# Performance work log

Measured on AMD Instinct MI355X. Metric: run time of the kernel, lower is better.

Reference implementation:

```python
"""Hybrid decoder trunk: 2 layers (interleaved + parallel token mixers) with causal conv gated MLP channel mixers.

Layer 0 (even): RMSNorm -> one combined input projection whose columns are split between an RG-LRU
channel group (Griffin recurrent branch + GeLU gate branch) and a multi-head latent attention head group
(DeepSeek-V3 style: low-rank q / kv latents plus a decoupled rotary key) -> outputs concatenated -> one
output projection -> residual add.  Layer 1 (odd): RMSNorm -> one combined input projection to mLSTM
q/k/v/output-gate/input-gate/forget-gate -> chunkwise mLSTM matrix memory -> per-head RMSNorm -> output
gate -> output projection -> residual add.  Every layer is followed by RMSNorm -> up projection -> width-3
causal depthwise conv over positions -> SiLU-gated product -> down projection -> residual add.  Final RMSNorm.

Inputs: x (BATCH, SEQ, D_MODEL) float32, positions (BATCH, SEQ) int32, plus weights.
Output: (BATCH, SEQ, D_MODEL).
"""
import jax, jax.numpy as jnp
from jax import lax

D_MODEL = 1024
BATCH = 1
SEQ = 16384
DEPTH = 2

N_EVEN = (DEPTH + 1) // 2
N_ODD = DEPTH // 2

LRU_WIDTH = 512
LRU_BLOCKS = 8
LRU_BLOCK = LRU_WIDTH // LRU_BLOCKS
LRU_CONV = 4
LRU_C = 8.0

MLA_HEADS = 8
Q_LORA = 256
KV_LORA = 128
QK_NOPE = 64
QK_ROPE = 32
V_HEAD = 64
ROPE_THETA = 10000.0
Q_BLOCK = 128

EVEN_IN = 2 * LRU_WIDTH + Q_LORA + KV_LORA + QK_ROPE
EVEN_MIX = LRU_WIDTH + MLA_HEADS * V_HEAD

M_HEADS = 4
M_QK = 128
M_V = 256
M_CHUNK = 64
GATE_CAP = 15.0
ODD_IN = 2 * M_HEADS * M_QK + 2 * M_HEADS * M_V + 2 * M_HEADS
ODD_MIX = M_HEADS * M_V

D_FF = 2816
FFN_CONV = 3
EPS = 1e-6


def rms_norm(x, g):
    xf = x.astype(jnp.float32)
    y = xf * lax.rsqrt(jnp.mean(xf * xf, axis=-1, keepdims=True) + EPS)
    return (y * g.astype(jnp.float32)).astype(x.dtype)


def causal_dwconv(x, w, b):
    k = w.shape[0]
    s = x.shape[1]
    xp = jnp.pad(x, ((0, 0), (k - 1, 0), (0, 0)))
    y = b
    for j in range(k):
        y = y + xp[:, j:j + s] * w[j]
    return y


def rope_cos_sin(positions):
    half = QK_ROPE // 2
    inv_freq = ROPE_THETA ** (-jnp.arange(half, dtype=jnp.float32) / half)
    ang = positions.astype(jnp.float32)[..., None] * inv_freq
    return jnp.cos(ang), jnp.sin(ang)


def apply_rope(x, cos, sin):
    x1, x2 = jnp.split(x.astype(jnp.float32), 2, axis=-1)
    return jnp.concatenate([x1 * cos - x2 * sin, x2 * cos + x1 * sin], axis=-1).astype(x.dtype)


def rg_lru(xr, gate, conv_w, conv_b, w_a, b_a, w_x, b_x, lam):
    bsz, s, _ = xr.shape
    xc = causal_dwconv(xr, conv_w, conv_b).astype(jnp.float32)
    xb = xc.reshape(bsz, s, LRU_BLOCKS, LRU_BLOCK)
    r = jax.nn.sigmoid(jnp.einsum("bsgi,gij->bsgj", xb, w_a.astype(jnp.float32)) + b_a).reshape(bsz, s, LRU_WIDTH)
    i = jax.nn.sigmoid(jnp.einsum("bsgi,gij->bsgj", xb, w_x.astype(jnp.float32)) + b_x).reshape(bsz, s, LRU_WIDTH)
    log_a = -LRU_C * r * jax.nn.softplus(-lam.astype(jnp.float32))
    a = jnp.exp(log_a)
    u = jnp.sqrt(-jnp.expm1(2.0 * log_a)) * (i * xc)

    def combine(left, right):
        a1, b1 = left
        a2, b2 = right
        return a1 * a2, a2 * b1 + b2

    _, h = lax.associative_scan(combine, (a, u), axis=1)
    return (h * jax.nn.gelu(gate.astype(jnp.float32))).astype(xr.dtype)


def causal_attention(q, k, v):
    bsz, s, h, dq = q.shape
    nb = s // Q_BLOCK
    qb = jnp.moveaxis(q.reshape(bsz, nb, Q_BLOCK, h, dq), 1, 0)
    key_idx = jnp.arange(s)
    neg = jnp.finfo(jnp.float32).min

    def one_block(args):
        blk, qi = args
        sc = jnp.einsum("bqhd,bkhd->bhqk", qi, k).astype(jnp.float32)
        q_idx = blk * Q_BLOCK + jnp.arange(Q_BLOCK)
        sc = jnp.where(key_idx[None, :] <= q_idx[:, None], sc, neg)
        p = jax.nn.softmax(sc, axis=-1).astype(v.dtype)
        return jnp.einsum("bhqk,bkhd->bqhd", p, v)

    out = lax.map(one_block, (jnp.arange(nb), qb))
    return jnp.moveaxis(out, 0, 1).reshape(bsz, s, h, v.shape[-1])


def mla(q_lat, kv_lat, k_rope, positions, q_norm_g, w_qb, kv_norm_g, w_kvb):
    bsz, s, _ = q_lat.shape
    q = (rms_norm(q_lat, q_norm_g) @ w_qb).reshape(bsz, s, MLA_HEADS, QK_NOPE + QK_ROPE)
    kv = (rms_norm(kv_lat, kv_norm_g) @ w_kvb).reshape(bsz, s, MLA_HEADS, QK_NOPE + V_HEAD)
    k_nope, v = kv[..., :QK_NOPE], kv[..., QK_NOPE:]
    cos, sin = rope_cos_sin(positions)
    q_pe = apply_rope(q[..., QK_NOPE:], cos[:, :, None, :], sin[:, :, None, :])
    k_pe = apply_rope(k_rope, cos, sin)
    scale = (QK_NOPE + QK_ROPE) ** -0.5
    q_full = jnp.concatenate([q[..., :QK_NOPE], q_pe], axis=-1) * scale
    k_full = jnp.concatenate([k_nope, jnp.broadcast_to(k_pe[:, :, None, :], (bsz, s, MLA_HEADS, QK_ROPE))], axis=-1)
    out = causal_attention(q_full, k_full, v)
    return out.reshape(bsz, s, MLA_HEADS * V_HEAD)


def even_mixer(h, positions, w_in, lru_conv_w, lru_conv_b, lru_w_a, lru_b_a, lru_w_x, lru_b_x, lru_lambda,
               q_norm_g, w_qb, kv_norm_g, w_kvb, w_out):
    z = h @ w_in
    c1 = LRU_WIDTH
    c2 = 2 * LRU_WIDTH
    c3 = c2 + Q_LORA
    c4 = c3 + KV_LORA
    xr, gate, q_lat, kv_lat, k_rope = jnp.split(z, [c1, c2, c3, c4], axis=-1)
    y_lru = rg_lru(xr, gate, lru_conv_w, lru_conv_b, lru_w_a, lru_b_a, lru_w_x, lru_b_x, lru_lambda)
    y_mla = mla(q_lat, kv_lat, k_rope, positions, q_norm_g, w_qb, kv_norm_g, w_kvb)
    return jnp.concatenate([y_lru, y_mla.astype(y_lru.dtype)], axis=-1) @ w_out


def chunk_view(t, nc):
    bsz, s, h = t.shape[:3]
    t = t.reshape(bsz, nc, M_CHUNK, h, *t.shape[3:])
    return jnp.moveaxis(t, (1, 3), (0, 2))


def mlstm(q, k, v, i_pre, f_pre):
    bsz, s, h, dk = q.shape
    dv = v.shape[-1]
    nc = s // M_CHUNK
    q = q * dk ** -0.5
    log_f = jax.nn.log_sigmoid(f_pre)
    causal = jnp.tril(jnp.ones((M_CHUNK, M_CHUNK), dtype=bool))

    def step(carry, inp):
        c_st, n_st, m_st = carry
        qc, kc, vc, ic, fc = inp
        b = jnp.cumsum(fc, axis=-1)
        d = jnp.where(causal, b[..., :, None] - b[..., None, :] + ic[..., None, :], -jnp.inf)
        inter = b + m_st[..., None]
        m_t = jnp.maximum(inter, jnp.max(d, axis=-1))
        w = jnp.exp(d - m_t[..., None])
        g = jnp.exp(inter - m_t)
        sc = jnp.einsum("bhtd,bhsd->bhts", qc, kc) * w
        num = g[..., None] * jnp.einsum("bhtd,bhde->bhte", qc, c_st) + jnp.einsum("bhts,bhse->bhte", sc, vc)
        den = g * jnp.einsum("bhtd,bhd->bht", qc, n_st) + jnp.sum(sc, axis=-1)
        h_out = num / jnp.maximum(jnp.abs(den), jnp.exp(-m_t))[..., None]
        b_last = b[..., -1]
        w_end = b_last[..., None] - b + ic
        m_new = jnp.maximum(b_last + m_st, jnp.max(w_end, axis=-1))
        g_end = jnp.exp(b_last + m_st - m_new)
        w_s = jnp.exp(w_end - m_new[..., None])
        c_new = g_end[..., None, None] * c_st + jnp.einsum("bhs,bhsd,bhse->bhde", w_s, kc, vc)
        n_new = g_end[..., None] * n_st + jnp.einsum("bhs,bhsd->bhd", w_s, kc)
        return (c_new, n_new, m_new), h_out

    init = (jnp.zeros((bsz, h, dk, dv), jnp.float32), jnp.zeros((bsz, h, dk), jnp.float32),
            jnp.zeros((bsz, h), jnp.float32))
    xs = (chunk_view(q, nc), chunk_view(k, nc), chunk_view(v, nc), chunk_view(i_pre, nc), chunk_view(log_f, nc))
    _, hs = lax.scan(step, init, xs)
    return jnp.moveaxis(hs, (0, 2), (1, 3)).reshape(bsz, s, h, dv)


def soft_cap(t):
    return GATE_CAP * jnp.tanh(t / GATE_CAP)


def odd_mixer(h, w_in, b_igate, b_fgate, out_norm_g, w_out):
    bsz, s, _ = h.shape
    z = (h @ w_in).astype(jnp.float32)
    c1 = M_HEADS * M_QK
    c2 = 2 * c1
    c3 = c2 + M_HEADS * M_V
    c4 = c3 + M_HEADS * M_V
    c5 = c4 + M_HEADS
    q, k, v, o, ig, fg = jnp.split(z, [c1, c2, c3, c4, c5], axis=-1)
    ig = soft_cap(ig + b_igate.astype(jnp.float32))
    fg = soft_cap(fg + b_fgate.astype(jnp.float32))
    hh = mlstm(q.reshape(bsz, s, M_HEADS, M_QK), k.reshape(bsz, s, M_HEADS, M_QK),
               v.reshape(bsz, s, M_HEADS, M_V), ig, fg)
    hh = hh * lax.rsqrt(jnp.mean(hh * hh, axis=-1, keepdims=True) + EPS)
    y = hh.reshape(bsz, s, ODD_MIX) * out_norm_g.astype(jnp.float32) * jax.nn.sigmoid(o)
    return y.astype(h.dtype) @ w_out


def conv_ffn(h, w_up, conv_w, conv_b, w_down):
    u = causal_dwconv(h @ w_up, conv_w, conv_b)
    g, val = jnp.split(u, 2, axis=-1)
    return (jax.nn.silu(g) * val) @ w_down


def setup_inputs(seed: int = 0) -> dict:
    key = jax.random.key(seed)
    ks = iter(jax.random.split(key, 40))

    def w(shape, fan_in):
        return jax.random.normal(next(ks), shape, jnp.float32) * fan_in ** -0.5

    def gain(shape):
        return 1.0 + 0.05 * jax.random.normal(next(ks), shape, jnp.float32)

    def bias(shape, scale=0.02):
        return scale * jax.random.normal(next(ks), shape, jnp.float32)

    x = jax.random.normal(next(ks), (BATCH, SEQ, D_MODEL), jnp.float32)
    positions = jnp.broadcast_to(jnp.arange(SEQ, dtype=jnp.int32)[None, :], (BATCH, SEQ))
    a_init = jax.random.uniform(next(ks), (N_EVEN, LRU_WIDTH), jnp.float32, minval=0.9, maxval=0.999)
    lru_lambda = jnp.log(a_init) - jnp.log1p(-a_init)
    return {
        "x": x,
        "positions": positions,
        "e_norm_g": gain((N_EVEN, D_MODEL)),
        "e_w_in": w((N_EVEN, D_MODEL, EVEN_IN), D_MODEL),
        "e_lru_conv_w": w((N_EVEN, LRU_CONV, LRU_WIDTH), LRU_CONV),
        "e_lru_conv_b": bias((N_EVEN, LRU_WIDTH)),
        "e_lru_w_a": w((N_EVEN, LRU_BLOCKS, LRU_BLOCK, LRU_BLOCK), LRU_BLOCK),
        "e_lru_b_a": bias((N_EVEN, LRU_BLOCKS, LRU_BLOCK)),
        "e_lru_w_x": w((N_EVEN, LRU_BLOCKS, LRU_BLOCK, LRU_BLOCK), LRU_BLOCK),
        "e_lru_b_x": bias((N_EVEN, LRU_BLOCKS, LRU_BLOCK)),
        "e_lru_lambda": lru_lambda,
        "e_q_norm_g": gain((N_EVEN, Q_LORA)),
        "e_w_qb": w((N_EVEN, Q_LORA, MLA_HEADS * (QK_NOPE + QK_ROPE)), Q_LORA),
        "e_kv_norm_g": gain((N_EVEN, KV_LORA)),
        "e_w_kvb": w((N_EVEN, KV_LORA, MLA_HEADS * (QK_NOPE + V_HEAD)), KV_LORA),
        "e_w_out": w((N_EVEN, EVEN_MIX, D_MODEL), EVEN_MIX),
        "o_norm_g": gain((N_ODD, D_MODEL)),
        "o_w_in": w((N_ODD, D_MODEL, ODD_IN), D_MODEL),
        "o_b_igate": bias((N_ODD, M_HEADS), 0.1),
        "o_b_fgate": 3.0 + 3.0 * jax.random.uniform(next(ks), (N_ODD, M_HEADS), jnp.float32),
        "o_out_norm_g": gain((N_ODD, ODD_MIX)),
        "o_w_out": w((N_ODD, ODD_MIX, D_MODEL), ODD_MIX),
        "f_norm_g": gain((DEPTH, D_MODEL)),
        "f_w_up": w((DEPTH, D_MODEL, 2 * D_FF), D_MODEL),
        "f_conv_w": w((DEPTH, FFN_CONV, 2 * D_FF), FFN_CONV),
        "f_conv_b": bias((DEPTH, 2 * D_FF)),
        "f_w_down": w((DEPTH, D_FF, D_MODEL), D_FF),
        "final_norm_g": gain((D_MODEL,)),
    }


def reference(x, positions, e_norm_g, e_w_in, e_lru_conv_w, e_lru_conv_b, e_lru_w_a, e_lru_b_a, e_lru_w_x,
              e_lru_b_x, e_lru_lambda, e_q_norm_g, e_w_qb, e_kv_norm_g, e_w_kvb, e_w_out, o_norm_g, o_w_in,
              o_b_igate, o_b_fgate, o_out_norm_g, o_w_out, f_norm_g, f_w_up, f_conv_w, f_conv_b, f_w_down,
              final_norm_g):
    h = x
    for layer in range(DEPTH):
        j = layer // 2
        if layer % 2 == 0:
            h = h + even_mixer(rms_norm(h, e_norm_g[j]), positions, e_w_in[j], e_lru_conv_w[j], e_lru_conv_b[j],
                               e_lru_w_a[j], e_lru_b_a[j], e_lru_w_x[j], e_lru_b_x[j], e_lru_lambda[j],
                               e_q_norm_g[j], e_w_qb[j], e_kv_norm_g[j], e_w_kvb[j], e_w_out[j])
        else:
            h = h + odd_mixer(rms_norm(h, o_norm_g[j]), o_w_in[j], o_b_igate[j], o_b_fgate[j],
                              o_out_norm_g[j], o_w_out[j])
        h = h + conv_ffn(rms_norm(h, f_norm_g[layer]), f_w_up[layer], f_conv_w[layer], f_conv_b[layer],
                         f_w_down[layer])
    return rms_norm(h, final_norm_g)
```

## Files before the change

kernel.hip:

```cpp
#include <hip/hip_runtime.h>
#include <hip/hip_cooperative_groups.h>
#include <cstdio>
#include <cstdint>
namespace cg = cooperative_groups;

typedef unsigned short bf16_t;
typedef short bf16x8 __attribute__((ext_vector_type(8)));
typedef short s16x4 __attribute__((ext_vector_type(4)));
typedef float f32x2 __attribute__((ext_vector_type(2)));
typedef float f32x4 __attribute__((ext_vector_type(4)));
typedef float f32x16 __attribute__((ext_vector_type(16)));
typedef unsigned u32x2 __attribute__((ext_vector_type(2)));
typedef unsigned u32x4 __attribute__((ext_vector_type(4)));
typedef __bf16 bf16x2_t __attribute__((ext_vector_type(2)));
#define LAS __attribute__((address_space(3)))
#define DI __device__ __forceinline__

constexpr int S = 16384;
constexpr float EPS = 1e-6f;
constexpr float LOG2E = 1.4426950408889634f;

constexpr size_t O_W1T = 0;
constexpr size_t O_WQT = O_W1T + (size_t)1536 * 1024 * 2;
constexpr size_t O_WKT = O_WQT + (size_t)768 * 256 * 2;
constexpr size_t O_WVT = O_WKT + (size_t)512 * 256 * 2;
constexpr size_t O_WRIT = O_WVT + (size_t)512 * 256 * 2;
constexpr size_t O_WO1T = O_WRIT + (size_t)1024 * 512 * 2;
constexpr size_t O_WUPT = O_WO1T + (size_t)1024 * 1024 * 2;
constexpr size_t SZ_WUPT = (size_t)5632 * 1024 * 2;
constexpr size_t O_WDNT = O_WUPT + 2 * SZ_WUPT;
constexpr size_t SZ_WDNT = (size_t)1024 * 2816 * 2;
constexpr size_t O_WOINT = O_WDNT + 2 * SZ_WDNT;
constexpr size_t O_WO2T = O_WOINT + (size_t)3072 * 1024 * 2;
constexpr size_t O_ROWSS = O_WO2T + (size_t)1024 * 1024 * 2;
constexpr size_t O_RSQ = O_ROWSS + (size_t)5 * S * 4;
constexpr size_t O_RSKV = O_RSQ + (size_t)S * 4;
constexpr size_t O_CSTAB = O_RSKV + (size_t)S * 4;
constexpr size_t O_CHA = O_CSTAB + (size_t)S * 32 * 4;
constexpr size_t O_CHH = O_CHA + (size_t)256 * 512 * 4;
constexpr size_t O_GB = O_CHH + (size_t)256 * 512 * 4;
constexpr size_t O_GE = O_GB + (size_t)4 * S * 4;
constexpr size_t O_GPM = O_GE + (size_t)4 * S * 4;
constexpr size_t O_BL = O_GPM + (size_t)4 * S * 4;
constexpr size_t O_ML = O_BL + 4096;
constexpr size_t O_MST = O_ML + 4096;
constexpr size_t O_NST = O_MST + 4096;
constexpr size_t O_BAR = O_NST + (size_t)256 * 4 * 128 * 4;
constexpr size_t BAR_BYTES = 16384;
constexpr size_t O_XB = O_BAR + BAR_BYTES;
constexpr size_t XB_ROWS = 16648;
constexpr size_t O_ARENA = O_XB + XB_ROWS * 2048;
constexpr size_t O_Z = O_ARENA;
constexpr size_t O_XC = O_Z + (size_t)S * 1536 * 2;
constexpr size_t O_QB = O_XC + (size_t)S * 512 * 2;
constexpr size_t O_KB = O_QB + (size_t)8 * S * 96 * 2;
constexpr size_t O_VT = O_KB + (size_t)8 * S * 96 * 2;
constexpr size_t O_MIX = O_VT + (size_t)512 * S * 2;
constexpr size_t O_END0 = O_MIX + (size_t)S * 1024 * 2;
constexpr size_t O_ACT = O_ARENA;
constexpr size_t O_RI = O_XB;
constexpr size_t O_CST = O_XB;
constexpr size_t O_QOK = O_CST + (size_t)256 * 4 * 256 * 128 * 2;
constexpr size_t O_KVT = O_QOK + (size_t)S * 2048 * 2;
constexpr size_t O_END1 = O_KVT + (size_t)1536 * S * 2;
constexpr size_t WS_NEED = (O_END0 > O_END1 ? O_END0 : O_END1);
static_assert(WS_NEED <= (size_t)268435456, "workspace");
static_assert(O_QOK >= O_ARENA, "QOK must not overlap XB");
static_assert(O_ACT + (size_t)(S + 240) * 2816 * 2 <= (size_t)268435456, "act");

constexpr int LDS_BYTES = 147456;

struct Args {
    const float* in[28];
    float* out;
    unsigned char* ws;
    int pad; int pad2;
};

struct ArgP { const __attribute__((address_space(4))) Args* p;
    DI const float* in(int i) const { return p->in[i]; } DI float* out() const { return p->out; } DI unsigned char* ws() const { return p->ws; } };
DI unsigned pk2(float lo, float hi) { f32x2 v = {lo, hi}; bf16x2_t b = __builtin_convertvector(v, bf16x2_t); return __builtin_bit_cast(unsigned, b); }
DI bf16_t f2bf(float f) { return (bf16_t)(pk2(f, 0.f) & 0xffffu); }
DI int ltid(int wv) { asm volatile("" : "+s"(wv)); int l = __builtin_amdgcn_mbcnt_hi(~0u, __builtin_amdgcn_mbcnt_lo(~0u, 0u)); return wv * 64 + l; }
DI int lbid() { int t = blockIdx.x; asm volatile("" : "+s"(t)); return t; }
DI float bf2f(bf16_t b) { return __uint_as_float(((unsigned)b) << 16); }
DI float bflo(unsigned u) { return __uint_as_float(u << 16); }
DI float bfhi(unsigned u) { return __uint_as_float(u & 0xffff0000u); }
DI float wave_sum(float v) {
#pragma unroll
    for (int o = 1; o < 64; o <<= 1) v += __shfl_xor(v, o);
    return v;
}
DI float fexp(float x) { return __builtin_amdgcn_exp2f(x * LOG2E); }
DI float sigmoidf_(float x) { return __builtin_amdgcn_rcpf(1.f + fexp(-x)); }
DI int crow(int r, int hi) { return (r & 3) + 8 * (r >> 2) + 4 * hi; }
DI float rs_from_ss(float ss) { return rsqrtf(ss * (1.f / 1024.f) + EPS); }

namespace pg8 {
constexpr int BM = 256, BK = 64, HALF = 128, HTB = HALF * BK * 2, STAGE_BYTES = 8 * HTB, NXCD = 8, WGM = 8;
DI int lds_byte(int r, int c) { const int st = (r >> 4) * 2 + (c >> 5), rr = r & 15, cc = c & 31, ob = rr * 64 + cc * 2; return st * 1024 + (ob ^ (((ob >> 9) & 1) << 5)); }
DI void stage_rc(int b, int& R, int& C) { const int st = b / 1024, sb = b % 1024, swz = sb ^ (((sb >> 9) & 1) << 5); R = (st >> 1) * 16 + swz / 64; C = (st & 1) * 32 + (swz % 64) / 2; }
DI int perm32(int rho) { const int n = rho >> 4, i = rho & 15; return 8 * (i >> 2) + 4 * n + (i & 3); }
struct Unit { int pm, pn; };
struct StaticOrder {
    int nM, nN, nwg, G, c;
    DI void init(int nM_, int nN_, int G_, int c_) { nM = nM_; nN = nN_; nwg = nM * nN; G = G_; c = c_; }
    DI bool next(int i, Unit& u) const {
        const long L = (long)i * G + c; if (L >= nwg) return false;
        int wgid = (int)L; { const int q = nwg / NXCD, r = nwg % NXCD, xcd = wgid % NXCD, off = wgid / NXCD; wgid = (xcd < r ? xcd * (q + 1) : r * (q + 1) + (xcd - r) * q) + off; }
        const int nig = WGM * nN, gid = wgid / nig, fm = gid * WGM, gsz = (nM - fm) < WGM ? (nM - fm) : WGM;
        u.pm = fm + ((wgid % nig) % gsz); u.pn = (wgid % nig) / gsz; return true;
    }
};

template <bool AMAP, class Epi>
DI void gemm_phase(int wv, LAS unsigned char* lds, const bf16_t* A, int lda, const bf16_t* Bt, int ldb, int K_, int nM, int nN, const Epi& E, int rot = 0) {
    int K = K_; asm volatile("" : "+s"(K));
    const int tid = ltid(wv), wid = __builtin_amdgcn_readfirstlane(tid >> 6), lane = tid & 63, wr = wid >> 2, wc = wid & 3, fr = lane & 15, fq = lane >> 4;
    const int nt = K / BK;
    StaticOrder SO; { int c_ = lbid() - rot; if (c_ < 0) c_ += (int)gridDim.x; SO.init(nM, nN, (int)gridDim.x, c_); }
    unsigned voffA[2], voffB[2];
#pragma unroll
    for (int i = 0; i < 2; ++i) { int R, C; stage_rc(tid * 16 + i * 8192, R, C); const int Rb = (R & ~31) + perm32(R & 31);
        const int Ra = AMAP ? (62 * (R >> 6) + (R & 63) - 2) : R;
        voffA[i] = (unsigned)((Ra + (AMAP ? 2 : 0)) * lda + C) * 2u; voffB[i] = (unsigned)(Rb * ldb + C) * 2u; }
    const size_t kstep = (size_t)(BK * 2);
    const size_t hstepA = (size_t)(AMAP ? 124 : 128) * lda * 2, hstepB = (size_t)HALF * ldb * 2;
    const size_t tstepA = 2 * hstepA, tstepB = 2 * hstepB;
    const unsigned ldsw = (unsigned)wid * 1024u;
    const int aoff = lds_byte(wr * 64 + fr, fq * 8), boff = lds_byte(wc * 32 + fr, fq * 8);
#define PG8_SA(b, h) (((b) * 2 + (h)) * HTB)
#define PG8_SB(b, h) ((4 + (b) * 2 + (h)) * HTB)
#define PG8_STAGE(bufoff, gbase, voff) do { _Pragma("unroll") for (int _i = 0; _i < 2; ++_i) \
        __builtin_amdgcn_global_load_lds((const unsigned*)((const char*)(gbase) + (voff)[_i]), (LAS unsigned*)(lds + (bufoff) + ldsw + _i * 8192), 16, 0, 0); } while (0)
#define PG8_LDA(dst, b, h) do { _Pragma("unroll") for (int m = 0; m < 4; ++m) _Pragma("unroll") for (int k = 0; k < 2; ++k) dst[m][k] = *(const LAS bf16x8*)(lds + PG8_SA(b, h) + aoff + m * 2048 + k * 1024); } while (0)
#define PG8_LDB(dst, b, h) do { _Pragma("unroll") for (int n = 0; n < 2; ++n) _Pragma("unroll") for (int k = 0; k < 2; ++k) dst[n][k] = *(const LAS bf16x8*)(lds + PG8_SB(b, h) + boff + n * 2048 + k * 1024); } while (0)
#define PG8_MMA(ai, bj, At, Bt_) do { __builtin_amdgcn_s_setprio(1); _Pragma("unroll") for (int m = 0; m < 4; ++m) _Pragma("unroll") for (int n = 0; n < 2; ++n) _Pragma("unroll") for (int k = 0; k < 2; ++k) \
        acc[ai][bj][m][n] = __builtin_amdgcn_mfma_f32_16x16x32_bf16(Bt_[n][k], At[m][k], acc[ai][bj][m][n], 0, 0, 0); __builtin_amdgcn_s_setprio(0); } while (0)
#define PG8_WAIT_V(n) asm volatile("s_waitcnt vmcnt(" #n ")" ::: "memory")
#define PG8_WAIT_L(n) asm volatile("s_waitcnt lgkmcnt(" #n ")" ::: "memory")
#define PG8_BAR __builtin_amdgcn_s_barrier()
#define PG8_SCHED __builtin_amdgcn_sched_barrier(0)
    if (AMAP) A -= 2 * lda;
    Unit cur, nxt; int ui = 0;
    if (!SO.next(0, cur)) return;
    f32x4 acc[2][2][4][2];
#pragma unroll
    for (int a = 0; a < 2; ++a)
#pragma unroll
        for (int b = 0; b < 2; ++b)
#pragma unroll
            for (int m = 0; m < 4; ++m)
#pragma unroll
                for (int n = 0; n < 2; ++n) acc[a][b][m][n] = (f32x4){0.f, 0.f, 0.f, 0.f};
    bf16x8 At[4][2], B0[2][2], B1[2][2];
    const char* cA = (const char*)A + (size_t)cur.pm * tstepA; const char* cB = (const char*)Bt + (size_t)cur.pn * tstepB;
    PG8_STAGE(PG8_SB(0, 0), cB, voffB); PG8_STAGE(PG8_SA(0, 0), cA, voffA); PG8_STAGE(PG8_SB(0, 1), cB + hstepB, voffB); PG8_STAGE(PG8_SA(0, 1), cA + hstepA, voffA);
    if (wr == 1) PG8_BAR;
    PG8_WAIT_V(4); PG8_BAR;
    PG8_STAGE(PG8_SB(1, 0), cB + kstep, voffB); PG8_STAGE(PG8_SA(1, 0), cA + kstep, voffA); PG8_STAGE(PG8_SB(1, 1), cB + hstepB + kstep, voffB);
    PG8_WAIT_V(6); PG8_BAR;
    for (;;) {
        const bool has_next = SO.next(ui + 1, nxt);
        const char* nA = has_next ? (const char*)A + (size_t)nxt.pm * tstepA : cA; const char* nB = has_next ? (const char*)Bt + (size_t)nxt.pn * tstepB : cB;
        for (int t = 0; t < nt; t += 2) {
            const bool last = (t == nt - 2);
            const char* a1 = cA + (size_t)(t + 1) * kstep;
            const char* a2 = last ? nA : cA + (size_t)(t + 2) * kstep; const char* b2 = last ? nB : cB + (size_t)(t + 2) * kstep;
            const char* a3 = a2 + kstep; const char* b3 = b2 + kstep;
            PG8_LDB(B0, 0, 0); PG8_SCHED; PG8_LDA(At, 0, 0); PG8_STAGE(PG8_SA(1, 1), a1 + hstepA, voffA);
            PG8_WAIT_L(8); PG8_BAR; PG8_WAIT_L(0); PG8_MMA(0, 0, At, B0); PG8_BAR; PG8_SCHED;
            PG8_LDB(B1, 0, 1); PG8_STAGE(PG8_SB(0, 0), b2, voffB);
            PG8_BAR; PG8_WAIT_L(0); PG8_MMA(0, 1, At, B1); PG8_BAR;
            PG8_LDA(At, 0, 1); PG8_STAGE(PG8_SA(0, 0), a2, voffA);
            PG8_BAR; PG8_WAIT_L(0); PG8_MMA(1, 0, At, B0); PG8_BAR; PG8_SCHED;
            PG8_STAGE(PG8_SB(0, 1), b2 + hstepB, voffB);
            PG8_WAIT_V(6); PG8_BAR; PG8_MMA(1, 1, At, B1); PG8_BAR;
            PG8_LDB(B0, 1, 0); PG8_SCHED; PG8_LDA(At, 1, 0); PG8_STAGE(PG8_SA(0, 1), a2 + hstepA, voffA);
            PG8_WAIT_L(8); PG8_BAR; PG8_WAIT_L(0); PG8_MMA(0, 0, At, B0); PG8_BAR; PG8_SCHED;
            PG8_LDB(B1, 1, 1); PG8_STAGE(PG8_SB(1, 0), b3, voffB);
            PG8_BAR; PG8_WAIT_L(0); PG8_MMA(0, 1, At, B1); PG8_BAR;
            PG8_LDA(At, 1, 1); PG8_STAGE(PG8_SA(1, 0), a3, voffA);
            PG8_BAR; PG8_WAIT_L(0); PG8_MMA(1, 0, At, B0); PG8_BAR; PG8_SCHED;
            PG8_STAGE(PG8_SB(1, 1), b3 + hstepB, voffB);
            PG8_WAIT_V(6); PG8_BAR; PG8_MMA(1, 1, At, B1); PG8_BAR;
        }
        E(acc, cur, wr, wc, fr, fq);
        if (!has_next) break;
#pragma unroll
        for (int a = 0; a < 2; ++a)
#pragma unroll
            for (int b = 0; b < 2; ++b)
#pragma unroll
                for (int m = 0; m < 4; ++m)
#pragma unroll
                    for (int n = 0; n < 2; ++n) acc[a][b][m][n] = (f32x4){0.f, 0.f, 0.f, 0.f};
        cur = nxt; cA = nA; cB = nB; ++ui;
    }
    PG8_WAIT_V(0);
    if (wr == 0) PG8_BAR;
    PG8_BAR;
#undef PG8_SA
#undef PG8_SB
#undef PG8_STAGE
#undef PG8_LDA
#undef PG8_LDB
#undef PG8_MMA
#undef PG8_WAIT_V
#undef PG8_WAIT_L
#undef PG8_BAR
#undef PG8_SCHED
}
}
using pg8::Unit;
typedef f32x4 AccT[2][2][4][2];

template <int SMODE> struct EpiRowBf16 {
    bf16_t* O; int ldc; const float* sc;
    DI void operator()(const AccT& acc, const Unit& u, int wr, int wc, int fr, int fq) const {
        const int row0 = u.pm * 256 + wr * 64 + fr, col0 = u.pn * 256 + wc * 32 + 8 * fq;
#pragma unroll
        for (int ai = 0; ai < 2; ++ai)
#pragma unroll
            for (int m = 0; m < 4; ++m) { const int row = row0 + ai * 128 + m * 16;
                float s = 1.f; if (SMODE == 1) s = rs_from_ss(sc[row]); if (SMODE == 2) s = sc[row];
                bf16_t* rowp = O + (size_t)row * ldc + col0;
#pragma unroll
                for (int bj = 0; bj < 2; ++bj) { const f32x4 v0 = acc[ai][bj][m][0] * s, v1 = acc[ai][bj][m][1] * s;
                    u32x4 w; w.x = pk2(v0[0], v0[1]); w.y = pk2(v0[2], v0[3]); w.z = pk2(v1[0], v1[1]); w.w = pk2(v1[2], v1[3]);
                    *(u32x4*)(rowp + bj * 128) = w; } }
    }
};
template <int SMODE> struct EpiColBf16 {
    bf16_t* O; int ldc; const float* sc;
    DI void operator()(const AccT& acc, const Unit& u, int wr, int wc, int fr, int fq) const {
        const int row0 = u.pm * 256 + wr * 64 + fr, col0 = u.pn * 256 + wc * 32 + 8 * fq;
#pragma unroll
        for (int bj = 0; bj < 2; ++bj) { float s[8];
#pragma unroll
            for (int j = 0; j < 8; ++j) { const float x = sc[col0 + bj * 128 + j]; s[j] = (SMODE == 1) ? rs_from_ss(x) : x; }
#pragma unroll
            for (int ai = 0; ai < 2; ++ai)
#pragma unroll
                for (int m = 0; m < 4; ++m) { const int row = row0 + ai * 128 + m * 16; const f32x4 v0 = acc[ai][bj][m][0], v1 = acc[ai][bj][m][1];
                    u32x4 w; w.x = pk2(v0[0] * s[0], v0[1] * s[1]); w.y = pk2(v0[2] * s[2], v0[3] * s[3]); w.z = pk2(v1[0] * s[4], v1[1] * s[5]); w.w = pk2(v1[2] * s[6], v1[3] * s[7]);
                    *(u32x4*)(O + (size_t)row * ldc + col0 + bj * 128) = w; } }
    }
};
struct EpiQ {
    bf16_t* QB; const float* rsq; const float* cstab;
    DI void operator()(const AccT& acc, const Unit& u, int wr, int wc, int fr, int fq) const {
        const int row0 = u.pm * 256 + wr * 64 + fr, col0 = u.pn * 256 + wc * 32 + 8 * fq;
        const float QS = 0.10206207261596577f * LOG2E;
#pragma unroll
        for (int ai = 0; ai < 2; ++ai)
#pragma unroll
            for (int m = 0; m < 4; ++m) { const int t = row0 + ai * 128 + m * 16; const float s = rsq[t] * QS;
#pragma unroll
                for (int bj = 0; bj < 2; ++bj) { const int c = col0 + bj * 128, h = c / 96, d = c - h * 96;
                    f32x4 v0 = acc[ai][bj][m][0] * s, v1 = acc[ai][bj][m][1] * s;
                    if (d >= 64) { const int i0 = (d - 64) >> 1; const f32x4 cs0 = *(const f32x4*)(cstab + (size_t)t * 32 + 2 * i0), cs1 = *(const f32x4*)(cstab + (size_t)t * 32 + 2 * i0 + 4);
                        f32x4 a, b;
                        a[0] = v0[0] * cs0[0] - v0[1] * cs0[1]; a[1] = v0[1] * cs0[0] + v0[0] * cs0[1];
                        a[2] = v0[2] * cs0[2] - v0[3] * cs0[3]; a[3] = v0[3] * cs0[2] + v0[2] * cs0[3];
                        b[0] = v1[0] * cs1[0] - v1[1] * cs1[1]; b[1] = v1[1] * cs1[0] + v1[0] * cs1[1];
                        b[2] = v1[2] * cs1[2] - v1[3] * cs1[3]; b[3] = v1[3] * cs1[2] + v1[2] * cs1[3];
                        v0 = a; v1 = b; }
                    u32x4 w; w.x = pk2(v0[0], v0[1]); w.y = pk2(v0[2], v0[3]); w.z = pk2(v1[0], v1[1]); w.w = pk2(v1[2], v1[3]);
                    *(u32x4*)(QB + ((size_t)h * S + t) * 96 + d) = w; } }
    }
};
struct EpiK {
    bf16_t* KB; const float* rskv;
    DI void operator()(const AccT& acc, const Unit& u, int wr, int wc, int fr, int fq) const {
        const int row0 = u.pm * 256 + wr * 64 + fr, col0 = u.pn * 256 + wc * 32 + 8 * fq;
#pragma unroll
        for (int ai = 0; ai < 2; ++ai)
#pragma unroll
            for (int m = 0; m < 4; ++m) { const int t = row0 + ai * 128 + m * 16; const float s = rskv[t];
#pragma unroll
                for (int bj = 0; bj < 2; ++bj) { const int c = col0 + bj * 128, h = c >> 6, d = c & 63;
                    const f32x4 v0 = acc[ai][bj][m][0] * s, v1 = acc[ai][bj][m][1] * s;
                    u32x4 w; w.x = pk2(v0[0], v0[1]); w.y = pk2(v0[2], v0[3]); w.z = pk2(v1[0], v1[1]); w.w = pk2(v1[2], v1[3]);
                    *(u32x4*)(KB + ((size_t)h * S + t) * 96 + d) = w; } }
    }
};
struct EpiRes {
    const float* res; float* HF; bf16_t* XB; float* rowss; int dry;
    DI void operator()(const AccT& acc, const Unit& u, int wr, int wc, int fr, int fq) const {
        const int row0 = u.pm * 256 + wr * 64 + fr, col0 = u.pn * 256 + wc * 32 + 8 * fq;
#pragma unroll
        for (int ai = 0; ai < 2; ++ai)
#pragma unroll
            for (int m = 0; m < 4; ++m) { const int t = row0 + ai * 128 + m * 16; float ss = 0.f;
#pragma unroll
                for (int bj = 0; bj < 2; ++bj) { const size_t o = (size_t)t * 1024 + col0 + bj * 128;
                    const f32x4 r0 = *(const f32x4*)(res + o), r1 = *(const f32x4*)(res + o + 4);
                    const f32x4 v0 = acc[ai][bj][m][0] + r0, v1 = acc[ai][bj][m][1] + r1;
                    if (!dry) { *(f32x4*)(HF + o) = v0; *(f32x4*)(HF + o + 4) = v1; }
                    u32x4 w; w.x = pk2(v0[0], v0[1]); w.y = pk2(v0[2], v0[3]); w.z = pk2(v1[0], v1[1]); w.w = pk2(v1[2], v1[3]);
                    if (!dry) *(u32x4*)(XB + o) = w;
                    ss += v0[0] * v0[0] + v0[1] * v0[1] + v0[2] * v0[2] + v0[3] * v0[3] + v1[0] * v1[0] + v1[1] * v1[1] + v1[2] * v1[2] + v1[3] * v1[3]; }
                ss += __shfl_xor(ss, 16); ss += __shfl_xor(ss, 32);
                if (fq == 0 && !dry) atomicAdd(rowss + t, ss); }
    }
};
DI float dpp_prev1(float cur, float prevm) {
    const int o = __builtin_amdgcn_update_dpp(0, __builtin_bit_cast(int, prevm), 0x121, 0xf, 0xf, false);
    return __builtin_bit_cast(float, __builtin_amdgcn_update_dpp(o, __builtin_bit_cast(int, cur), 0x111, 0xf, 0xf, false));
}
DI float dpp_prev2(float cur, float prevm) {
    const int o = __builtin_amdgcn_update_dpp(0, __builtin_bit_cast(int, prevm), 0x122, 0xf, 0xf, false);
    return __builtin_bit_cast(float, __builtin_amdgcn_update_dpp(o, __builtin_bit_cast(int, cur), 0x112, 0xf, 0xf, false));
}
struct EpiUp {
    bf16_t* ACT; const float* rowss; const float* cw; const float* cb; LAS unsigned char* plds;
    DI void operator()(const AccT& acc, const Unit& u, int wr, int wc, int fr, int fq) const {
        const int cl = u.pn * 128 + wc * 32 + 8 * fq;
        LAS float* P = (LAS float*)(plds + (wr * 4 + wc) * 1024);
        { const int lane = fq * 16 + fr, kind = lane >> 3, c4 = 4 * (lane & 7), k3 = kind & 3;
          const float* src = (k3 == 0 ? cb : cw + (k3 - 1) * 5632) + (kind >= 4 ? 2816 : 0) + u.pn * 128 + wc * 32 + c4;
          *(LAS f32x4*)(P + kind * 32 + c4) = *(const f32x4*)src; }
#pragma unroll
        for (int ai = 0; ai < 2; ++ai) {
            const int tok0 = u.pm * 248 + 62 * (2 * ai + wr) - 2 + fr;
            float rs[4];
#pragma unroll
            for (int m = 0; m < 4; ++m) { const int t = tok0 + 16 * m; const int tc = t < 0 ? 0 : (t >= S ? S - 1 : t); const float r = rs_from_ss(rowss[tc]); rs[m] = t < 0 ? 0.f : r; }
            const int row0 = fr < 2 ? (S + 236 + fr) : tok0;
#pragma unroll
            for (int n = 0; n < 2; ++n) {
                const int lc = 8 * fq + 4 * n;
                unsigned wpk[4][2];
#pragma unroll
                for (int jp = 0; jp < 2; ++jp) {
                    const f32x2 bg = *(const LAS f32x2*)(P + lc + 2 * jp), g0 = *(const LAS f32x2*)(P + 32 + lc + 2 * jp), g1 = *(const LAS f32x2*)(P + 64 + lc + 2 * jp), g2 = *(const LAS f32x2*)(P + 96 + lc + 2 * jp);
                    const f32x2 bv = *(const LAS f32x2*)(P + 128 + lc + 2 * jp), v0 = *(const LAS f32x2*)(P + 160 + lc + 2 * jp), v1 = *(const LAS f32x2*)(P + 192 + lc + 2 * jp), v2 = *(const LAS f32x2*)(P + 224 + lc + 2 * jp);
                    f32x2 G[4], V[4];
#pragma unroll
                    for (int m = 0; m < 4; ++m) { G[m] = (f32x2){acc[ai][0][m][n][2 * jp], acc[ai][0][m][n][2 * jp + 1]} * rs[m]; V[m] = (f32x2){acc[ai][1][m][n][2 * jp], acc[ai][1][m][n][2 * jp + 1]} * rs[m]; }
#pragma unroll
                    for (int m = 0; m < 4; ++m) {
                        const f32x2 zz = {0.f, 0.f}; const f32x2 Gp = m ? G[m - 1] : zz, Vp = m ? V[m - 1] : zz;
                        const f32x2 gp1 = {dpp_prev1(G[m].x, Gp.x), dpp_prev1(G[m].y, Gp.y)}, gp2 = {dpp_prev2(G[m].x, Gp.x), dpp_prev2(G[m].y, Gp.y)};
                        const f32x2 vp1 = {dpp_prev1(V[m].x, Vp.x), dpp_prev1(V[m].y, Vp.y)}, vp2 = {dpp_prev2(V[m].x, Vp.x), dpp_prev2(V[m].y, Vp.y)};
                        const f32x2 gc = bg + g0 * gp2 + g1 * gp1 + g2 * G[m];
                        const f32x2 vc = bv + v0 * vp2 + v1 * vp1 + v2 * V[m];
                        const f32x2 xe = gc * (-LOG2E);
                        f32x2 dn = {__builtin_amdgcn_exp2f(xe.x), __builtin_amdgcn_exp2f(xe.y)}; dn = dn + 1.0f;
                        const f32x2 rc = {__builtin_amdgcn_rcpf(dn.x), __builtin_amdgcn_rcpf(dn.y)};
                        const f32x2 rr = gc * rc * vc;
                        wpk[m][jp] = pk2(rr.x, rr.y); }
                }
#pragma unroll
                for (int m = 0; m < 4; ++m) { const int row = m ? tok0 + 16 * m : row0;
                    *(u32x2*)(ACT + (size_t)row * 2816 + cl + 4 * n) = (u32x2){wpk[m][0], wpk[m][1]}; }
                __builtin_amdgcn_sched_barrier(0);
            }
        }
    }
};

template <class F> DI void tr_items(const F& f, int Kdst, int Nrows, bf16_t* WT, LAS float* scr, int gw, int NGW, int lane, int& cum) {
    const int nblk = Nrows / 32, nitems = (Kdst / 64) * nblk;
    int first = (gw - cum) % NGW; if (first < 0) first += NGW; cum = (cum + nitems) % NGW;
    for (int item = first; item < nitems; item += NGW) {
        const int kb = item / nblk, nb = item % nblk, k0 = 64 * kb, n0 = 32 * nb;
        float tv[32];
#pragma unroll
        for (int i = 0; i < 32; ++i) tv[i] = f(k0 + 2 * i + (lane >> 5), n0 + (lane & 31));
#pragma unroll
        for (int i = 0; i < 32; ++i) scr[(2 * i + (lane >> 5)) * 33 + (lane & 31)] = tv[i];
        asm volatile("s_waitcnt lgkmcnt(0)" ::: "memory");
        const int c = lane & 7;
#pragma unroll
        for (int j = 0; j < 4; ++j) { const int n = (lane >> 3) + 8 * j; const LAS float* s = scr + (8 * c) * 33 + n;
            u32x4 o; o.x = pk2(s[0 * 33], s[1 * 33]); o.y = pk2(s[2 * 33], s[3 * 33]); o.z = pk2(s[4 * 33], s[5 * 33]); o.w = pk2(s[6 * 33], s[7 * 33]);
            *(u32x4*)(WT + (size_t)(n0 + n) * Kdst + k0 + 8 * c) = o; }
        asm volatile("s_waitcnt lgkmcnt(0)" ::: "memory");
    }
}
struct FW1 { const float* W; const float* g; DI float operator()(int k, int n) const { return n < 1440 ? W[(size_t)k * 1440 + n] * g[k] : 0.f; } };
struct FWQ { const float* W; const float* g; DI float operator()(int k, int n) const { const int h = n / 96, d = n - h * 96; int c = d; if (d >= 64) { const int r = d - 64; c = 64 + (r >> 1) + 16 * (r & 1); } return W[(size_t)k * 768 + h * 96 + c] * g[k]; } };
struct FWKV { const float* W; const float* g; int off; DI float operator()(int k, int n) const { return k < 128 ? W[(size_t)k * 1024 + (n >> 6) * 128 + off + (n & 63)] * g[k] : 0.f; } };
struct FWRI { const float* Wa; const float* Wx; DI float operator()(int k, int n) const { const float* W = n < 512 ? Wa : Wx; const int ch = n & 511, g = ch >> 6, j = ch & 63; return (k >> 6) == g ? W[(size_t)k * 64 + j] : 0.f; } };
struct FWP { const float* W; int N; DI float operator()(int k, int n) const { return W[(size_t)k * N + n]; } };
struct FWUP { const float* W; const float* g; DI float operator()(int k, int n) const { const int pn = n >> 8, r = n & 255; const int c = r < 128 ? 128 * pn + r : 2816 + 128 * pn + r - 128; return W[(size_t)k * 5632 + c] * g[k]; } };
struct FWOIN { const float* W; const float* g; DI float operator()(int k, int n) const {
    int c; float s = 1.f; if (n < 512) { c = n; s = 0.08838834764831845f; } else if (n < 1536) c = 2048 + (n - 512); else if (n < 2048) c = 512 + (n - 1536); else c = 1024 + (n - 2048);
    return W[(size_t)k * 3080 + c] * g[k] * s; } };

#ifndef PROPART
#define PROPART 7
#endif
DI void phase_prologue(int wv, const ArgP a, LAS unsigned char* lds, int parts) {
    unsigned char* ws = a.ws();
    const int tid = ltid(wv), wave = tid >> 6, lane = tid & 63;
    LAS float* scr = (LAS float*)(lds + wave * 8448);
    const int gw = blockIdx.x * 8 + wave, NGW = gridDim.x * 8; int cum = 0;
    if (parts & 1) {
    { FW1 f{a.in(3), a.in(2)}; tr_items(f, 1024, 1536, (bf16_t*)(ws + O_W1T), scr, gw, NGW, lane, cum); }
    { FWQ f{a.in(12), a.in(11)}; tr_items(f, 256, 768, (bf16_t*)(ws + O_WQT), scr, gw, NGW, lane, cum); }
    { FWKV f{a.in(14), a.in(13), 0}; tr_items(f, 256, 512, (bf16_t*)(ws + O_WKT), scr, gw, NGW, lane, cum); }
    { FWKV f{a.in(14), a.in(13), 64}; tr_items(f, 256, 512, (bf16_t*)(ws + O_WVT), scr, gw, NGW, lane, cum); }
    { FWRI f{a.in(6), a.in(8)}; tr_items(f, 512, 1024, (bf16_t*)(ws + O_WRIT), scr, gw, NGW, lane, cum); }
    { FWP f{a.in(15), 1024}; tr_items(f, 1024, 1024, (bf16_t*)(ws + O_WO1T), scr, gw, NGW, lane, cum); }
    for (int l = 0; l < 2; ++l) {
        { FWUP f{a.in(23) + (size_t)l * 1024 * 5632, a.in(22) + l * 1024}; tr_items(f, 1024, 5632, (bf16_t*)(ws + O_WUPT + l * SZ_WUPT), scr, gw, NGW, lane, cum); }
        { FWP f{a.in(26) + (size_t)l * 2816 * 1024, 1024}; tr_items(f, 2816, 1024, (bf16_t*)(ws + O_WDNT + l * SZ_WDNT), scr, gw, NGW, lane, cum); }
    }
    { FWOIN f{a.in(17), a.in(16)}; tr_items(f, 1024, 3072, (bf16_t*)(ws + O_WOINT), scr, gw, NGW, lane, cum); }
    { FWP f{a.in(21), 1024}; tr_items(f, 1024, 1024, (bf16_t*)(ws + O_WO2T), scr, gw, NGW, lane, cum); }
    }
    if (parts & 2) {
    const float* x = a.in(0); bf16_t* XB = (bf16_t*)(ws + O_XB) + 2 * 1024; float* rowss = (float*)(ws + O_ROWSS);
#pragma unroll 4
    for (int t = gw; t < S; t += NGW) {
        float ss = 0.f;
#pragma unroll
        for (int j = 0; j < 4; ++j) { const f32x4 v = *(const f32x4*)(x + (size_t)t * 1024 + j * 256 + lane * 4);
            ss += v[0] * v[0] + v[1] * v[1] + v[2] * v[2] + v[3] * v[3];
            u32x2 w; w.x = pk2(v[0], v[1]); w.y = pk2(v[2], v[3]); *(u32x2*)(XB + (size_t)t * 1024 + j * 256 + lane * 4) = w; }
        ss = wave_sum(ss);
        if (lane == 0) rowss[t] = ss;
        if (lane >= 1 && lane < 5) rowss[(size_t)lane * S + t] = 0.f;
    }
    }
    if (parts & 4) {
    const int* pos = (const int*)a.in(1); float* cst = (float*)(ws + O_CSTAB);
    for (int e = blockIdx.x * 512 + tid; e < S * 16; e += gridDim.x * 512) { const int t = e >> 4, i = e & 15;
        const float invf = __builtin_amdgcn_exp2f(-(float)i * (13.287712379549449f / 16.f)); const float ang = (float)pos[t] * invf;
        const float k = rintf(ang * 0.15915494309189535f);
        float r = fmaf(-k, 6.28318548202514648f, ang); r = fmaf(-k, -1.7484555e-7f, r);
        const float rr = r * 0.15915494309189535f;
        cst[2 * e] = __builtin_amdgcn_cosf(rr); cst[2 * e + 1] = __builtin_amdgcn_sinf(rr); }
    }
}

DI void phase_l0_prep(int wv, const ArgP a) {
    unsigned char* ws = a.ws();
    const bf16_t* Z = (const bf16_t*)(ws + O_Z); bf16_t* XC = (bf16_t*)(ws + O_XC); bf16_t* KB = (bf16_t*)(ws + O_KB);
    float* rsq = (float*)(ws + O_RSQ); float* rskv = (float*)(ws + O_RSKV); const float* cst = (const float*)(ws + O_CSTAB);
    const float* cw = a.in(4); const float* cb = a.in(5);
    const int tid = ltid(wv), wave = tid >> 6, lane = tid & 63;
#pragma unroll 2
    for (int e = blockIdx.x * 512 + tid; e < S * 64; e += gridDim.x * 512) { const int t = e >> 6, c0 = (e & 63) * 8;
        float acc[8];
#pragma unroll
        for (int j = 0; j < 8; ++j) acc[j] = cb[c0 + j];
#pragma unroll
        for (int k = 0; k < 4; ++k) { const int tt = t - 3 + k; if (tt < 0) continue;
            const u32x4 v = *(const u32x4*)(Z + (size_t)tt * 1536 + c0);
            const f32x4 w0 = *(const f32x4*)(cw + k * 512 + c0), w1 = *(const f32x4*)(cw + k * 512 + c0 + 4);
            acc[0] += w0[0] * bflo(v.x); acc[1] += w0[1] * bfhi(v.x); acc[2] += w0[2] * bflo(v.y); acc[3] += w0[3] * bfhi(v.y);
            acc[4] += w1[0] * bflo(v.z); acc[5] += w1[1] * bfhi(v.z); acc[6] += w1[2] * bflo(v.w); acc[7] += w1[3] * bfhi(v.w); }
        u32x4 o; o.x = pk2(acc[0], acc[1]); o.y = pk2(acc[2], acc[3]); o.z = pk2(acc[4], acc[5]); o.w = pk2(acc[6], acc[7]);
        *(u32x4*)(XC + (size_t)t * 512 + c0) = o; }
#pragma unroll 4
    for (int t = blockIdx.x * 8 + wave; t < S; t += gridDim.x * 8) {
        const bf16_t* zr = Z + (size_t)t * 1536;
        float sq = 0.f, skv = 0.f;
        { const u32x2 v = *(const u32x2*)(zr + 1024 + lane * 4); const float p0 = bflo(v.x), p1 = bfhi(v.x), p2 = bflo(v.y), p3 = bfhi(v.y); sq = p0 * p0 + p1 * p1 + p2 * p2 + p3 * p3; }
        { const unsigned v = *(const unsigned*)(zr + 1280 + lane * 2); const float p0 = bflo(v), p1 = bfhi(v); skv = p0 * p0 + p1 * p1; }
        sq = wave_sum(sq); skv = wave_sum(skv);
        if (lane == 0) { rsq[t] = rsqrtf(sq * (1.f / 256.f) + EPS); rskv[t] = rsqrtf(skv * (1.f / 128.f) + EPS); }
        if (lane < 16) { const float x1 = bf2f(zr[1408 + lane]), x2 = bf2f(zr[1424 + lane]); const float c = cst[(size_t)t * 32 + 2 * lane], s = cst[(size_t)t * 32 + 2 * lane + 1];
            const unsigned w = pk2(x1 * c - x2 * s, x2 * c + x1 * s);
#pragma unroll
            for (int h = 0; h < 8; ++h) *(unsigned*)(KB + ((size_t)h * S + t) * 96 + 64 + 2 * lane) = w; }
    }
}

DI void lru_coeff(float rpre, float ipre, float xc, float sp8, float& av, float& uv) {
    const float r = sigmoidf_(rpre), ig = sigmoidf_(ipre);
    const float la = -sp8 * r;
    av = fexp(la);
    uv = sqrtf(fmaxf(-expm1f(2.f * la), 0.f)) * (ig * xc);
}
DI void phase_lru_s1(int wv, const ArgP a) {
    unsigned char* ws = a.ws(); const int ch = ltid(wv);
    const bf16_t* RI = (const bf16_t*)(ws + O_RI); const bf16_t* XC = (const bf16_t*)(ws + O_XC);
    float* CHA = (float*)(ws + O_CHA); float* CHH = (float*)(ws + O_CHH);
    const float ba = a.in(7)[ch], bx = a.in(9)[ch]; const float lam = a.in(10)[ch];
    const float sp8 = 8.f * log1pf(expf(-lam));
    for (int c = blockIdx.x; c < 256; c += gridDim.x) {
        float A = 1.f, H = 0.f;
#pragma unroll 8
        for (int i = 0; i < 64; ++i) { const size_t t = (size_t)c * 64 + i;
            float av, uv; lru_coeff(bf2f(RI[t * 1024 + ch]) + ba, bf2f(RI[t * 1024 + 512 + ch]) + bx, bf2f(XC[t * 512 + ch]), sp8, av, uv);
            A *= av; H = av * H + uv; }
        CHA[c * 512 + ch] = A; CHH[c * 512 + ch] = H;
    }
}
DI void phase_lru_s3(int wv, const ArgP a) {
    unsigned char* ws = a.ws(); const int ch = ltid(wv);
    const bf16_t* RI = (const bf16_t*)(ws + O_RI); const bf16_t* XC = (const bf16_t*)(ws + O_XC); const bf16_t* Z = (const bf16_t*)(ws + O_Z);
    const float* CHA = (const float*)(ws + O_CHA); const float* CHH = (const float*)(ws + O_CHH); bf16_t* MIX = (bf16_t*)(ws + O_MIX);
    const float ba = a.in(7)[ch], bx = a.in(9)[ch]; const float lam = a.in(10)[ch];
    const float sp8 = 8.f * log1pf(expf(-lam));
    for (int c = blockIdx.x; c < 256; c += gridDim.x) {
        float H = 0.f;
#pragma unroll 8
        for (int cc = 0; cc < c; ++cc) H = CHA[cc * 512 + ch] * H + CHH[cc * 512 + ch];
#pragma unroll 4
        for (int i = 0; i < 64; ++i) { const size_t t = (size_t)c * 64 + i;
            float av, uv; lru_coeff(bf2f(RI[t * 1024 + ch]) + ba, bf2f(RI[t * 1024 + 512 + ch]) + bx, bf2f(XC[t * 512 + ch]), sp8, av, uv);
            H = av * H + uv;
            const float g = bf2f(Z[t * 1536 + 512 + ch]);
            const float y = 0.7978845608028654f * (g + 0.044715f * g * g * g);
            const float th = 1.f - 2.f * __builtin_amdgcn_rcpf(1.f + fexp(2.f * y));
            MIX[t * 1024 + ch] = f2bf(H * 0.5f * g * (1.f + th)); }
    }
}

constexpr int AT_KROW = 208, AT_VROW = 136, AT_KT = 64 * AT_KROW, AT_VT = 64 * AT_VROW;
DI float rowmax32(const f32x16& p0, const f32x16& p1) {
    float a = fmaxf(fmaxf(p0[0], p0[1]), p1[0]), b = fmaxf(fmaxf(p0[2], p0[3]), p1[1]); a = fmaxf(fmaxf(a, p1[2]), p1[3]);
#pragma unroll
    for (int r = 4; r < 16; r += 4) { a = fmaxf(fmaxf(a, p0[r]), p0[r + 1]); b = fmaxf(fmaxf(b, p0[r + 2]), p0[r + 3]); a = fmaxf(fmaxf(a, p1[r]), p1[r + 1]); b = fmaxf(fmaxf(b, p1[r + 2]), p1[r + 3]); }
    const float m = fmaxf(a, b);
    return fmaxf(m, __shfl_xor(m, 32));
}
DI void attn_unit(int wv, int h, int qb, const bf16_t* QB, const bf16_t* KB, const bf16_t* VT, bf16_t* MIX, LAS unsigned char* lds) {
    const int tid = ltid(wv), lane = tid & 63, r32 = lane & 31, hi = lane >> 5; const int wid = __builtin_amdgcn_readfirstlane(tid >> 6);
    const int qg = qb * 256 + wid * 32 + r32;
    const bf16_t* Kh = KB + (size_t)h * S * 96; const bf16_t* Vh = VT + (size_t)h * 64 * S;
    bf16x8 qf[6];
    { const bf16_t* qp = QB + ((size_t)h * S + qg) * 96 + 8 * hi;
#pragma unroll
      for (int s = 0; s < 6; ++s) qf[s] = *(const bf16x8*)(qp + 16 * s); }
    f32x16 o0 = {}, o1 = {}, negm = {};
    float mref = 0.f, lrun = 0.f;
    const int NT = 4 * qb + 4, wlim = 4 * qb + (wid >> 1);
    const int kc0 = tid, kkey0 = kc0 / 12, kpart0 = kc0 % 12;
    const int kc1 = tid + 512, kkey1 = kc1 / 12, kpart1 = kc1 % 12;
    const int vdv = tid >> 3, vpart = tid & 7;
    u32x4 rk0, rk1 = {}, rv;
#define AT_LOADK(t_) do { const size_t kb_ = (size_t)(t_) * 64; rk0 = *(const u32x4*)(Kh + (kb_ + kkey0) * 96 + kpart0 * 8); if (tid < 256) rk1 = *(const u32x4*)(Kh + (kb_ + kkey1) * 96 + kpart1 * 8); } while (0)
#define AT_LOADV(t_) do { rv = *(const u32x4*)(Vh + (size_t)vdv * S + (size_t)(t_) * 64 + vpart * 8); } while (0)
#define AT_WRITEK(t_) do { LAS unsigned char* Ks_ = lds + ((t_) & 1) * AT_KT; *(LAS u32x4*)(Ks_ + kkey0 * AT_KROW + kpart0 * 16) = rk0; if (tid < 256) *(LAS u32x4*)(Ks_ + kkey1 * AT_KROW + kpart1 * 16) = rk1; } while (0)
#define AT_WRITEV(t_) do { LAS unsigned char* Vs_ = lds + 2 * AT_KT + ((t_) & 1) * AT_VT; *(LAS u32x2*)(Vs_ + vdv * AT_VROW + vpart * 16) = (u32x2){rv.x, rv.y}; *(LAS u32x2*)(Vs_ + vdv * AT_VROW + vpart * 16 + 8) = (u32x2){rv.z, rv.w}; } while (0)
#define AT_QK(P0, P1, t_) do { const LAS unsigned char* Ks_ = lds + ((t_) & 1) * AT_KT + r32 * AT_KROW + 16 * hi; f32x16 c0_ = negm, c1_ = negm; \
        _Pragma("unroll") for (int s = 0; s < 6; ++s) { const bf16x8 k0_ = *(const LAS bf16x8*)(Ks_ + 32 * s), k1_ = *(const LAS bf16x8*)(Ks_ + 32 * AT_KROW + 32 * s); \
            c0_ = __builtin_amdgcn_mfma_f32_32x32x16_bf16(k0_, qf[s], c0_, 0, 0, 0); c1_ = __builtin_amdgcn_mfma_f32_32x32x16_bf16(k1_, qf[s], c1_, 0, 0, 0); } \
        P0 = c0_; P1 = c1_; } while (0)
#define AT_SM1(P0, P1, MOFF, t_, MASK) do { \
        { const float d_ = mref - MOFF; if (__any(d_ != 0.f)) { _Pragma("unroll") for (int r = 0; r < 16; ++r) { P0[r] -= d_; P1[r] -= d_; } } } \
        if (MASK && (t_) == wlim) { const int kbase_ = (t_) * 64 + 4 * hi; \
            _Pragma("unroll") for (int r = 0; r < 16; ++r) { const int kv_ = kbase_ + (r & 3) + 8 * (r >> 2); if (kv_ > qg) P0[r] = -1e30f; if (kv_ + 32 > qg) P1[r] = -1e30f; } } \
        const float mx_ = rowmax32(P0, P1); \
        if ((t_) == 0 || __any(mx_ > 8.f)) { const float dl_ = ((t_) == 0) ? mx_ : fmaxf(mx_, 0.f); mref += dl_; \
            _Pragma("unroll") for (int r = 0; r < 16; ++r) { P0[r] -= dl_; P1[r] -= dl_; } \
            const float al_ = __builtin_amdgcn_exp2f(-dl_); lrun *= al_; \
            _Pragma("unroll") for (int r = 0; r < 16; ++r) { o0[r] *= al_; o1[r] *= al_; negm[r] = -mref; } asm volatile("" : "+v"(negm)); } \
    } while (0)
#define AT_SM2(P0, P1, t_) do { \
        float ps_ = 0.f; \
        _Pragma("unroll") for (int r = 0; r < 16; ++r) { P0[r] = __builtin_amdgcn_exp2f(P0[r]); P1[r] = __builtin_amdgcn_exp2f(P1[r]); ps_ += P0[r] + P1[r]; } \
        lrun += ps_; \
        const LAS unsigned char* Vs_ = lds + 2 * AT_KT + ((t_) & 1) * AT_VT + r32 * AT_VROW + 8 * hi; \
        _Pragma("unroll") for (int ks = 0; ks < 4; ++ks) { u32x4 w_; \
            if (ks < 2) { w_.x = pk2(P0[8 * ks], P0[8 * ks + 1]); w_.y = pk2(P0[8 * ks + 2], P0[8 * ks + 3]); w_.z = pk2(P0[8 * ks + 4], P0[8 * ks + 5]); w_.w = pk2(P0[8 * ks + 6], P0[8 * ks + 7]); } \
            else { w_.x = pk2(P1[8 * ks - 16], P1[8 * ks - 15]); w_.y = pk2(P1[8 * ks - 14], P1[8 * ks - 13]); w_.z = pk2(P1[8 * ks - 12], P1[8 * ks - 11]); w_.w = pk2(P1[8 * ks - 10], P1[8 * ks - 9]); } \
            const bf16x8 pa_ = __builtin_bit_cast(bf16x8, w_); \
            const u32x2 a0_ = *(const LAS u32x2*)(Vs_ + 32 * ks), a1_ = *(const LAS u32x2*)(Vs_ + 32 * ks + 16); \
            const u32x2 b0_ = *(const LAS u32x2*)(Vs_ + 32 * AT_VROW + 32 * ks), b1_ = *(const LAS u32x2*)(Vs_ + 32 * AT_VROW + 32 * ks + 16); \
            o0 = __builtin_amdgcn_mfma_f32_32x32x16_bf16(__builtin_bit_cast(bf16x8, (u32x4){a0_.x, a0_.y, a1_.x, a1_.y}), pa_, o0, 0, 0, 0); \
            o1 = __builtin_amdgcn_mfma_f32_32x32x16_bf16(__builtin_bit_cast(bf16x8, (u32x4){b0_.x, b0_.y, b1_.x, b1_.y}), pa_, o1, 0, 0, 0); } \
    } while (0)
#define AT_STEPM(C0, C1, MC, N0, N1, MN, t_) do { \
        AT_WRITEK((t_) + 1); AT_WRITEV(t_); \
        __syncthreads(); \
        AT_LOADK((t_) + 2); AT_LOADV((t_) + 1); \
        AT_SM1(C0, C1, MC, t_, 0); MN = mref; AT_QK(N0, N1, (t_) + 1); AT_SM2(C0, C1, t_); \
    } while (0)
#define AT_STEPB(C0, C1, MC, N0, N1, MN, t_) do { \
        if ((t_) + 1 < NT) AT_WRITEK((t_) + 1); AT_WRITEV(t_); \
        __syncthreads(); \
        if ((t_) + 2 < NT) AT_LOADK((t_) + 2); if ((t_) + 1 < NT) AT_LOADV((t_) + 1); \
        if ((t_) + 1 <= wlim) { MN = mref; AT_QK(N0, N1, (t_) + 1); } \
        if ((t_) <= wlim) { AT_SM1(C0, C1, MC, t_, 1); AT_SM2(C0, C1, t_); } \
    } while (0)
    f32x16 pA0, pA1, pB0 = {}, pB1 = {}; float mA = 0.f, mB = 0.f;
    AT_LOADK(0); AT_WRITEK(0);
    __syncthreads();
    AT_LOADK(1); AT_LOADV(0);
    AT_QK(pA0, pA1, 0);
    int t = 0;
    for (; t < 4 * qb; t += 2) {
        AT_STEPM(pA0, pA1, mA, pB0, pB1, mB, t);
        AT_STEPM(pB0, pB1, mB, pA0, pA1, mA, t + 1);
    }
    for (; t < NT; t += 2) {
        AT_STEPB(pA0, pA1, mA, pB0, pB1, mB, t);
        AT_STEPB(pB0, pB1, mB, pA0, pA1, mA, t + 1);
    }
#undef AT_STEPM
#undef AT_STEPB
#undef AT_LOADK
#undef AT_LOADV
#undef AT_WRITEK
#undef AT_WRITEV
#undef AT_QK
#undef AT_SM1
#undef AT_SM2
    lrun += __shfl_xor(lrun, 32);
    const float inv = 1.f / lrun;
    bf16_t* op = MIX + (size_t)qg * 1024 + 512 + h * 64;
#pragma unroll
    for (int g = 0; g < 4; ++g) { const int dv = 8 * g + 4 * hi;
        u32x2 w; w.x = pk2(o0[4 * g] * inv, o0[4 * g + 1] * inv); w.y = pk2(o0[4 * g + 2] * inv, o0[4 * g + 3] * inv); *(u32x2*)(op + dv) = w;
        u32x2 w2; w2.x = pk2(o1[4 * g] * inv, o1[4 * g + 1] * inv); w2.y = pk2(o1[4 * g + 2] * inv, o1[4 * g + 3] * inv); *(u32x2*)(op + 32 + dv) = w2; }
    __syncthreads();
}
DI void phase_attn(int wv, const ArgP a, LAS unsigned char* lds) {
    unsigned char* ws = a.ws();
    const bf16_t* QB = (const bf16_t*)(ws + O_QB); const bf16_t* KB = (const bf16_t*)(ws + O_KB); const bf16_t* VT = (const bf16_t*)(ws + O_VT); bf16_t* MIX = (bf16_t*)(ws + O_MIX);
    for (int b = blockIdx.x; b < 256; b += gridDim.x) {
        const int v = (b & 7) * 32 + (b >> 3), h = v >> 5, s = v & 31;
        attn_unit(wv, h, 63 - s, QB, KB, VT, MIX, lds);
        attn_unit(wv, h, s, QB, KB, VT, MIX, lds);
    }
}

DI void phase_m_gates(int wv, const ArgP a, LAS unsigned char* lds) {
    unsigned char* ws = a.ws(); const int tid = ltid(wv), wave = tid >> 6, lane = tid & 63;
    const float* HF = a.out(); const float* rowss = (const float*)(ws + O_ROWSS) + 2 * S;
    const float* Wg = a.in(17); const float* gn = a.in(16);
    LAS float* wgs = (LAS float*)lds;
    LAS float* pre = (LAS float*)(lds + 32768);
    float* GB = (float*)(ws + O_GB); float* GE = (float*)(ws + O_GE); float* GPM = (float*)(ws + O_GPM);
    float* BL = (float*)(ws + O_BL); float* ML = (float*)(ws + O_ML);
    for (int e = tid; e < 8192; e += 512) { const int k = e >> 3, j = e & 7; wgs[e] = Wg[(size_t)k * 3080 + 3072 + j] * gn[k]; }
    __syncthreads();
    for (int c = blockIdx.x; c < 256; c += gridDim.x) {
#pragma unroll 4
        for (int i = 0; i < 8; ++i) { const int t = c * 64 + wave * 8 + i;
            float acc[8];
#pragma unroll
            for (int j = 0; j < 8; ++j) acc[j] = 0.f;
#pragma unroll
            for (int jj = 0; jj < 4; ++jj) { const int k0 = jj * 256 + lane * 4; const f32x4 hv = *(const f32x4*)(HF + (size_t)t * 1024 + k0);
#pragma unroll
                for (int kk = 0; kk < 4; ++kk) { const f32x4 w0 = *(const LAS f32x4*)(wgs + (k0 + kk) * 8), w1 = *(const LAS f32x4*)(wgs + (k0 + kk) * 8 + 4);
                    acc[0] += hv[kk] * w0[0]; acc[1] += hv[kk] * w0[1]; acc[2] += hv[kk] * w0[2]; acc[3] += hv[kk] * w0[3];
                    acc[4] += hv[kk] * w1[0]; acc[5] += hv[kk] * w1[1]; acc[6] += hv[kk] * w1[2]; acc[7] += hv[kk] * w1[3]; } }
            const float rs = rs_from_ss(rowss[t]);
#pragma unroll
            for (int j = 0; j < 8; ++j) { const float v = wave_sum(acc[j]) * rs; if (lane == j) pre[(wave * 8 + i) * 8 + j] = v; }
        }
        __syncthreads();
        if (wave < 4) { const int h = wave; const float bi = a.in(18)[h], bfg = a.in(19)[h];
            const float ig = 15.f * tanhf((pre[lane * 8 + h] + bi) * (1.f / 15.f));
            const float fg = 15.f * tanhf((pre[lane * 8 + 4 + h] + bfg) * (1.f / 15.f));
            float b = -log1pf(expf(-fg));
#pragma unroll
            for (int o = 1; o < 64; o <<= 1) { const float v = __shfl_up(b, o); if (lane >= o) b += v; }
            const float e = ig - b; float pm = e;
#pragma unroll
            for (int o = 1; o < 64; o <<= 1) { const float v = __shfl_up(pm, o); if (lane >= o) pm = fmaxf(pm, v); }
            const size_t o_ = (size_t)h * S + c * 64 + lane; GB[o_] = b; GE[o_] = e; GPM[o_] = pm;
            if (lane == 63) { BL[c * 4 + h] = b; ML[c * 4 + h] = b + pm; } }
        __syncthreads();
    }
}
DI void phase_m_dc(int wv, const ArgP a) {
    unsigned char* ws = a.ws(); const int tid = ltid(wv), lane = tid & 63, r32 = lane & 31, hi = lane >> 5; const int w = __builtin_amdgcn_readfirstlane(tid >> 6);
    const float* BL = (const float*)(ws + O_BL); const float* ML = (const float*)(ws + O_ML); float* NST = (float*)(ws + O_NST);
    const float* GE = (const float*)(ws + O_GE); const bf16_t* KVT = (const bf16_t*)(ws + O_KVT); bf16_t* CST = (bf16_t*)(ws + O_CST);
    for (int u = blockIdx.x; u < 1024; u += gridDim.x) {
        const int c = u >> 2, h = u & 3; const size_t t0 = (size_t)c * 64;
        const float emax = ML[c * 4 + h] - BL[c * 4 + h];
        bf16x8 bfr[4];
        { const bf16_t* vp = KVT + (size_t)(512 + h * 256 + 32 * w + r32) * S + t0 + 8 * hi; const float* gp = GE + (size_t)h * S + t0 + 8 * hi;
#pragma unroll
          for (int ks = 0; ks < 4; ++ks) { const u32x4 v = *(const u32x4*)(vp + 16 * ks); const f32x4 e0 = *(const f32x4*)(gp + 16 * ks), e1 = *(const f32x4*)(gp + 16 * ks + 4);
              u32x4 o; o.x = pk2(bflo(v.x) * fexp(e0[0] - emax), bfhi(v.x) * fexp(e0[1] - emax)); o.y = pk2(bflo(v.y) * fexp(e0[2] - emax), bfhi(v.y) * fexp(e0[3] - emax));
              o.z = pk2(bflo(v.z) * fexp(e1[0] - emax), bfhi(v.z) * fexp(e1[1] - emax)); o.w = pk2(bflo(v.w) * fexp(e1[2] - emax), bfhi(v.w) * fexp(e1[3] - emax));
              bfr[ks] = __builtin_bit_cast(bf16x8, o); } }
        const bf16_t* kp = KVT + (size_t)(h * 128 + r32) * S + t0 + 8 * hi;
        bf16_t* op = CST + ((size_t)(c * 4 + h) * 256 + 32 * w + r32) * 128 + 4 * hi;
#pragma unroll
        for (int rb = 0; rb < 4; ++rb) { f32x16 acc = {};
#pragma unroll
            for (int ks = 0; ks < 4; ++ks) { const bf16x8 ka = *(const bf16x8*)(kp + (size_t)(32 * rb) * S + 16 * ks); acc = __builtin_amdgcn_mfma_f32_32x32x16_bf16(ka, bfr[ks], acc, 0, 0, 0); }
#pragma unroll
            for (int g = 0; g < 4; ++g) { u32x2 o; o.x = pk2(acc[4 * g], acc[4 * g + 1]); o.y = pk2(acc[4 * g + 2], acc[4 * g + 3]); *(u32x2*)(op + 32 * rb + 8 * g) = o; } }
        if (tid < 128) { const bf16_t* kr = KVT + (size_t)(h * 128 + tid) * S + t0; const float* gp = GE + (size_t)h * S + t0; float s = 0.f;
#pragma unroll
            for (int p = 0; p < 8; ++p) { const u32x4 v = *(const u32x4*)(kr + 8 * p); const f32x4 e0 = *(const f32x4*)(gp + 8 * p), e1 = *(const f32x4*)(gp + 8 * p + 4);
                s += bflo(v.x) * fexp(e0[0] - emax) + bfhi(v.x) * fexp(e0[1] - emax) + bflo(v.y) * fexp(e0[2] - emax) + bfhi(v.y) * fexp(e0[3] - emax)
                   + bflo(v.z) * fexp(e1[0] - emax) + bfhi(v.z) * fexp(e1[1] - emax) + bflo(v.w) * fexp(e1[2] - emax) + bfhi(v.w) * fexp(e1[3] - emax); }
            NST[(size_t)(c * 4 + h) * 128 + tid] = s; }
    }
}
DI void phase_m_comb(int wv, const ArgP a, LAS unsigned char* lds, int dry) {
    unsigned char* ws = a.ws(); const int tid = ltid(wv);
    const float* BL = (const float*)(ws + O_BL); const float* ML = (const float*)(ws + O_ML); float* MST = (float*)(ws + O_MST); float* NST = (float*)(ws + O_NST);
    bf16_t* CST = (bf16_t*)(ws + O_CST);
    LAS float* bls = (LAS float*)lds; LAS float* mls = bls + 1024; LAS float* ga = mls + 1024; LAS float* gb = ga + 1024;
    for (int e = tid; e < 1024; e += 512) { bls[e] = BL[e]; mls[e] = ML[e]; }
    __syncthreads();
    if (tid < 256) { const int h = tid >> 6, l = tid & 63;
        float a_ = 0.f, b_ = -1e30f;
#pragma unroll
        for (int k = 0; k < 4; ++k) { const float bl = bls[(4 * l + k) * 4 + h], ml = mls[(4 * l + k) * 4 + h]; a_ += bl; b_ = fmaxf(b_ + bl, ml); }
        float pa = a_, pb = b_;
#pragma unroll
        for (int o = 1; o < 64; o <<= 1) { const float qa = __shfl_up(pa, o), qb = __shfl_up(pb, o); if (l >= o) { pb = fmaxf(qb + pa, pb); pa = qa + pa; } }
        float ea = __shfl_up(pa, 1), eb_ = __shfl_up(pb, 1); if (l == 0) { ea = 0.f; eb_ = -1e30f; }
        float m = fmaxf(0.f + ea, eb_);
#pragma unroll
        for (int k = 0; k < 4; ++k) { const int c = 4 * l + k; const float bl = bls[c * 4 + h], ml = mls[c * 4 + h]; const float mn = fmaxf(bl + m, ml);
            ga[c * 4 + h] = fexp(bl + m - mn); gb[c * 4 + h] = fexp(ml - mn);
            if (blockIdx.x == 0 && !dry) MST[c * 4 + h] = m;
            m = mn; } }
    __syncthreads();
    for (int eb = blockIdx.x; eb < 129; eb += gridDim.x) {
        if (eb < 128) { const int h = eb >> 5; unsigned* p = (unsigned*)(CST + (size_t)h * 32768 + (size_t)(eb & 31) * 1024 + 2 * tid); float C0 = 0.f, C1 = 0.f;
            for (int c = 0; c < 256; c += 64) { unsigned d[64];
#pragma unroll
                for (int k = 0; k < 64; ++k) d[k] = p[(size_t)(c + k) * 65536];
#pragma unroll
                for (int k = 0; k < 64; ++k) { if (!dry) p[(size_t)(c + k) * 65536] = pk2(C0, C1); const float a_ = ga[(c + k) * 4 + h], b_ = gb[(c + k) * 4 + h]; C0 = a_ * C0 + b_ * bflo(d[k]); C1 = a_ * C1 + b_ * bfhi(d[k]); } }
        } else { const int h = tid >> 7; float* p = NST + tid; float C = 0.f;
            for (int c = 0; c < 256; c += 8) { float d[8];
#pragma unroll
                for (int k = 0; k < 8; ++k) d[k] = p[(size_t)(c + k) * 512];
#pragma unroll
                for (int k = 0; k < 8; ++k) { if (!dry) p[(size_t)(c + k) * 512] = C; C = ga[(c + k) * 4 + h] * C + gb[(c + k) * 4 + h] * d[k]; } } }
    }
    __syncthreads();
}
constexpr int MC_QROW = 272, MC_SROW = 144;
constexpr int MC_QS = 0, MC_KS = 64 * MC_QROW, MC_SC = 2 * 64 * MC_QROW, MC_F = MC_SC + 64 * MC_SROW;
DI void phase_m_out(int wv, const ArgP a, LAS unsigned char* lds, int dry) {
    unsigned char* ws = a.ws(); const int tid = ltid(wv), lane = tid & 63, r32 = lane & 31, hi = lane >> 5; const int w = __builtin_amdgcn_readfirstlane(tid >> 6);
    bf16_t* QOK = (bf16_t*)(ws + O_QOK); const bf16_t* KVT = (const bf16_t*)(ws + O_KVT); const bf16_t* CST = (const bf16_t*)(ws + O_CST);
    const float* GB = (const float*)(ws + O_GB); const float* GE = (const float*)(ws + O_GE); const float* GPM = (const float*)(ws + O_GPM);
    const float* MST = (const float*)(ws + O_MST); const float* NST = (const float*)(ws + O_NST); const float* ong = a.in(20);
    LAS unsigned char* Qs = lds + MC_QS; LAS unsigned char* Ks = lds + MC_KS; LAS unsigned char* Sc = lds + MC_SC;
    LAS float* F = (LAS float*)(lds + MC_F);
    LAS float* f_b = F, *f_e = F + 64, *f_m = F + 128, *f_g = F + 192, *f_qn = F + 256, *f_ps = F + 320  , *f_n = F + 576  , *f_part = F + 704  ;
    for (int u = blockIdx.x; u < 1024; u += gridDim.x) {
        const int c = u >> 2, h = u & 3; const size_t t0 = (size_t)c * 64;
        for (int e = tid; e < 1024; e += 512) { const int r = e >> 4, p = e & 15;
            *(LAS u32x4*)(Qs + r * MC_QROW + p * 16) = *(const u32x4*)(QOK + (t0 + r) * 2048 + h * 128 + p * 8);
            *(LAS u32x4*)(Ks + r * MC_QROW + p * 16) = *(const u32x4*)(QOK + (t0 + r) * 2048 + 1536 + h * 128 + p * 8); }
        if (tid < 64) { const float mstv = MST[c * 4 + h]; const float b = GB[(size_t)h * S + t0 + tid], e = GE[(size_t)h * S + t0 + tid], pm = GPM[(size_t)h * S + t0 + tid];
            const float m = b + fmaxf(mstv, pm); f_b[tid] = b; f_e[tid] = e; f_m[tid] = m; f_g[tid] = fexp(b + mstv - m); }
        if (tid >= 64 && tid < 192) f_n[tid - 64] = NST[(size_t)(c * 4 + h) * 128 + tid - 64];
        __syncthreads();
        if (w < 4) {
            const int sb = w & 1, tb = w >> 1; const int tl = 32 * tb + r32;
            f32x16 x = {};
#pragma unroll
            for (int ks = 0; ks < 8; ++ks) {
                const bf16x8 ka = *(const LAS bf16x8*)(Ks + (32 * sb + r32) * MC_QROW + (16 * ks + 8 * hi) * 2);
                const bf16x8 qb = *(const LAS bf16x8*)(Qs + tl * MC_QROW + (16 * ks + 8 * hi) * 2);
                x = __builtin_amdgcn_mfma_f32_32x32x16_bf16(ka, qb, x, 0, 0, 0); }
            const float bt = f_b[tl], mt = f_m[tl]; float ps = 0.f;
#pragma unroll
            for (int g = 0; g < 4; ++g) { float v[4];
#pragma unroll
                for (int j = 0; j < 4; ++j) { const int sl = 32 * sb + 8 * g + 4 * hi + j; const float wgt = (sl <= tl) ? fexp(bt + f_e[sl] - mt) : 0.f; v[j] = x[4 * g + j] * wgt; ps += v[j]; }
                u32x2 o; o.x = pk2(v[0], v[1]); o.y = pk2(v[2], v[3]);
                *(LAS u32x2*)(Sc + tl * MC_SROW + (32 * sb + 8 * g + 4 * hi) * 2) = o; }
            f_ps[(sb * 2 + hi) * 64 + tl] = ps;
        } else {
            const int tl = 16 * (w - 4) + (lane >> 2), qq = lane & 3; float s = 0.f;
#pragma unroll
            for (int p = 0; p < 4; ++p) { const u32x4 v = *(const LAS u32x4*)(Qs + tl * MC_QROW + (32 * qq + 8 * p) * 2); LAS float* np = f_n + 32 * qq + 8 * p;
                s += bflo(v.x) * np[0] + bfhi(v.x) * np[1] + bflo(v.y) * np[2] + bfhi(v.y) * np[3] + bflo(v.z) * np[4] + bfhi(v.z) * np[5] + bflo(v.w) * np[6] + bfhi(v.w) * np[7]; }
            s += __shfl_xor(s, 1); s += __shfl_xor(s, 2);
            if (qq == 0) f_qn[tl] = s;
        }
        __syncthreads();
        f32x16 acc0 = {}, acc1 = {};
        { const bf16_t* cp = CST + ((size_t)(c * 4 + h) * 256 + 32 * w + r32) * 128 + 8 * hi;
#pragma unroll
          for (int ks = 0; ks < 8; ++ks) { const bf16x8 ca = *(const bf16x8*)(cp + 16 * ks);
              const bf16x8 q0 = *(const LAS bf16x8*)(Qs + r32 * MC_QROW + (16 * ks + 8 * hi) * 2), q1 = *(const LAS bf16x8*)(Qs + (32 + r32) * MC_QROW + (16 * ks + 8 * hi) * 2);
              acc0 = __builtin_amdgcn_mfma_f32_32x32x16_bf16(ca, q0, acc0, 0, 0, 0); acc1 = __builtin_amdgcn_mfma_f32_32x32x16_bf16(ca, q1, acc1, 0, 0, 0); } }
        const float g0 = f_g[r32], g1 = f_g[32 + r32];
#pragma unroll
        for (int r = 0; r < 16; ++r) { acc0[r] *= g0; acc1[r] *= g1; }
        { const bf16_t* vp = KVT + (size_t)(512 + h * 256 + 32 * w + r32) * S + t0 + 8 * hi;
#pragma unroll
          for (int ks = 0; ks < 4; ++ks) { const bf16x8 va = *(const bf16x8*)(vp + 16 * ks);
              const bf16x8 s0 = *(const LAS bf16x8*)(Sc + r32 * MC_SROW + (16 * ks + 8 * hi) * 2), s1 = *(const LAS bf16x8*)(Sc + (32 + r32) * MC_SROW + (16 * ks + 8 * hi) * 2);
              acc0 = __builtin_amdgcn_mfma_f32_32x32x16_bf16(va, s0, acc0, 0, 0, 0); acc1 = __builtin_amdgcn_mfma_f32_32x32x16_bf16(va, s1, acc1, 0, 0, 0); } }
        float inv[2];
#pragma unroll
        for (int tb = 0; tb < 2; ++tb) { const int tl = 32 * tb + r32;
            const float den = f_g[tl] * f_qn[tl] + f_ps[tl] + f_ps[64 + tl] + f_ps[128 + tl] + f_ps[192 + tl];
            inv[tb] = 1.f / fmaxf(fabsf(den), fexp(-f_m[tl])); }
        float ss0 = 0.f, ss1 = 0.f;
#pragma unroll
        for (int r = 0; r < 16; ++r) { acc0[r] *= inv[0]; acc1[r] *= inv[1]; ss0 += acc0[r] * acc0[r]; ss1 += acc1[r] * acc1[r]; }
        ss0 += __shfl_xor(ss0, 32); ss1 += __shfl_xor(ss1, 32);
        if (hi == 0) { f_part[w * 64 + r32] = ss0; f_part[w * 64 + 32 + r32] = ss1; }
        __syncthreads();
        float rn[2];
#pragma unroll
        for (int tb = 0; tb < 2; ++tb) { float s = 0.f;
#pragma unroll
            for (int ww = 0; ww < 8; ++ww) s += f_part[ww * 64 + 32 * tb + r32];
            rn[tb] = rsqrtf(s * (1.f / 256.f) + EPS); }
#pragma unroll
        for (int tb = 0; tb < 2; ++tb) { bf16_t* op = QOK + (t0 + 32 * tb + r32) * 2048 + 512 + h * 256 + 32 * w;
#pragma unroll
            for (int g = 0; g < 4; ++g) { const int dv = 8 * g + 4 * hi; const u32x2 ov = *(const u32x2*)(op + dv);
                const f32x4 gg = *(const f32x4*)(ong + h * 256 + 32 * w + dv);
                const float og[4] = {bflo(ov.x), bfhi(ov.x), bflo(ov.y), bfhi(ov.y)}; float y[4];
#pragma unroll
                for (int j = 0; j < 4; ++j) { const float hv = (tb ? acc1[4 * g + j] : acc0[4 * g + j]) * rn[tb]; y[j] = hv * gg[j] * sigmoidf_(og[j]); }
                u32x2 o; o.x = pk2(y[0], y[1]); o.y = pk2(y[2], y[3]); if (!dry) *(u32x2*)(op + dv) = o; } }
        __syncthreads();
    }
}

DI void phase_final(int wv, const ArgP a) {
    float* out = a.out(); const float* rowss = (const float*)(a.ws() + O_ROWSS) + 4 * S; const float* g = a.in(27);
    for (size_t e = (size_t)blockIdx.x * 512 + ltid(wv); e < (size_t)S * 256; e += (size_t)gridDim.x * 512) { const int t = (int)(e >> 8), c = (int)(e & 255) * 4;
        const float rs = rs_from_ss(rowss[t]); f32x4 v = *(f32x4*)(out + (size_t)t * 1024 + c); const f32x4 gg = *(const f32x4*)(g + c);
        v = v * rs * gg; *(f32x4*)(out + (size_t)t * 1024 + c) = v; }
}

#ifndef DIS
#define DIS 0u
#endif
#ifndef REP
#define REP 0u
#endif
#ifndef XSYNC
#define XSYNC 0
#endif

#define XB_TMO      128
#define XB_XCNT(j)  (256  + 64 * (j))
#define XB_XSUB(j)  (1280 + 64 * (j))
#define XB_XGEN(j)  (2304 + 64 * (j))
#define XB_TOP      3328
#define XB_TOPGEN   3392
#define XB_SPIN_CAP (1u << 18)
DI unsigned xb_ld(unsigned* p) { return __hip_atomic_load(p, __ATOMIC_RELAXED, __HIP_MEMORY_SCOPE_AGENT); }
DI unsigned xb_add(unsigned* p, unsigned v) { return __hip_atomic_fetch_add(p, v, __ATOMIC_RELAXED, __HIP_MEMORY_SCOPE_AGENT); }
DI unsigned xb_xcc_id() { return (unsigned)__builtin_amdgcn_s_getreg((3 << 11) | 20) & 0xFu; }
#define XB_SPIN(cond, bar) do { unsigned _sp = 0; while (cond) { __builtin_amdgcn_s_sleep(1); \
    if ((++_sp & 255u) == 0u) { if (xb_ld(&(bar)[XB_TMO])) break; if (_sp > XB_SPIN_CAP) { atomicAdd(&(bar)[XB_TMO], 1u); break; } } } } while (0)
DI void xcd_barrier_complete(unsigned* bar, unsigned x, unsigned& nloc, unsigned& nx) {
    const unsigned G = gridDim.x;
    unsigned sum, cnt, mine, sp = 0u;
    for (;;) {
        sum = 0u; cnt = 0u; mine = 0u;
#pragma unroll
        for (unsigned j = 0; j < 16; ++j) { const unsigned c = xb_ld(&bar[XB_XCNT(j)]); sum += c; cnt += (c > 0u) ? 1u : 0u; mine = (j == x) ? c : mine; }
        if (sum == G) break;
        __builtin_amdgcn_s_sleep(1);
        if ((++sp & 255u) == 0u) { if (xb_ld(&bar[XB_TMO])) break; if (sp > XB_SPIN_CAP) { atomicAdd(&bar[XB_TMO], 1u); break; } }
    }
    nloc = mine > 0u ? mine : 1u; nx = cnt > 0u ? cnt : 1u;
}
DI void xcd_barrier(int wv, unsigned* bar, volatile LAS unsigned* st) {
    asm volatile("s_waitcnt vmcnt(0)" ::: "memory");
    __syncthreads();
    if (ltid(wv) == 0) {
        const unsigned x = xb_xcc_id();
        __builtin_amdgcn_s_waitcnt(0);
        unsigned nloc = st[0], nx = st[1];
        if (nloc == 0u) { xcd_barrier_complete(bar, x, nloc, nx); st[0] = nloc; st[1] = nx; }
        const unsigned old = xb_add(&bar[XB_XSUB(x)], 1u);
        const unsigned gen = old / nloc;
        if (old + 1u == (gen + 1u) * nloc) {
            __builtin_amdgcn_fence(__ATOMIC_RELEASE, "agent");
            asm volatile("s_waitcnt vmcnt(0)" ::: "memory");
            const unsigned og = xb_add(&bar[XB_TOP], 1u);
            const unsigned tg = og / nx;
            if (og + 1u == (tg + 1u) * nx) xb_add(&bar[XB_TOPGEN], 1u);
            else XB_SPIN(xb_ld(&bar[XB_TOPGEN]) == tg, bar);
            __builtin_amdgcn_fence(__ATOMIC_ACQUIRE, "agent");
            xb_add(&bar[XB_XGEN(x)], 1u);
            asm volatile("s_waitcnt vmcnt(0)" ::: "memory");
        } else {
            XB_SPIN(xb_ld(&bar[XB_XGEN(x)]) == gen, bar);
            __builtin_amdgcn_fence(__ATOMIC_ACQUIRE, "agent");
            asm volatile("s_waitcnt vmcnt(0)" ::: "memory");
        }
    }
    __syncthreads();
}
DI ArgP getargs() { ArgP r; r.p = (const __attribute__((address_space(4))) Args*)__builtin_amdgcn_kernarg_segment_ptr(); asm volatile("" : "+s"(r.p)); return r; }
#define WSB (getargs().ws())
#define XBP ((bf16_t*)(getargs().ws() + O_XB) + 2 * 1024)
#define RSS ((float*)(getargs().ws() + O_ROWSS))
#define HFP (getargs().out())
__global__ void __launch_bounds__(512, 2) fwd_kernel(Args a_unused) {
    extern __shared__ __attribute__((aligned(16))) unsigned char shm[];
    LAS unsigned char* lds = (LAS unsigned char*)shm;
    const int wv = __builtin_amdgcn_readfirstlane(threadIdx.x >> 6);
#define BARW ((unsigned*)(getargs().ws() + O_BAR))
#define BARST ((volatile LAS unsigned*)(lds + 139264))
#define GSYNC() xcd_barrier(wv, BARW, BARST)
    { unsigned* barw0 = BARW; if (threadIdx.x == 0) { BARST[0] = 0u; BARST[1] = 0u; (void)xb_add(&barw0[XB_XCNT(xb_xcc_id())], 1u); } }
    if (getargs().p->pad == 0x7fffffff) cg::this_grid().sync();

#if !(DIS & (1u << 0))
    for (int rep_ = 0; rep_ < ((REP >> 0) & 1u) + 1; ++rep_) { const int dry_ = rep_ < (int)((REP >> 0) & 1u); (void)dry_;
    phase_prologue(wv, getargs(), lds, dry_ ? PROPART : 7);
    }
#endif
    GSYNC();
#if !(DIS & (1u << 1))
    for (int rep_ = 0; rep_ < ((REP >> 1) & 1u) + 1; ++rep_) { const int dry_ = rep_ < (int)((REP >> 1) & 1u); (void)dry_;
    { EpiRowBf16<1> E{(bf16_t*)(WSB + O_Z), 1536, RSS};
      pg8::gemm_phase<false>(wv, lds, XBP, 1024, (const bf16_t*)(WSB + O_W1T), 1024, 1024, 64, 6, E); }
    }
#endif
    GSYNC();
#if !(DIS & (1u << 2))
    for (int rep_ = 0; rep_ < ((REP >> 2) & 1u) + 1; ++rep_) { const int dry_ = rep_ < (int)((REP >> 2) & 1u); (void)dry_;
    phase_l0_prep(wv, getargs());
    }
#endif
    GSYNC();
#if !(DIS & (1u << 3))
    for (int rep_ = 0; rep_ < ((REP >> 3) & 1u) + 1; ++rep_) { const int dry_ = rep_ < (int)((REP >> 3) & 1u); (void)dry_;
    { EpiRowBf16<0> E{(bf16_t*)(WSB + O_RI), 1024, nullptr};
      pg8::gemm_phase<false>(wv, lds, (const bf16_t*)(WSB + O_XC), 512, (const bf16_t*)(WSB + O_WRIT), 512, 512, 64, 4, E); }
    }
#endif
#if !(DIS & (1u << 4))
    for (int rep_ = 0; rep_ < ((REP >> 4) & 1u) + 1; ++rep_) { const int dry_ = rep_ < (int)((REP >> 4) & 1u); (void)dry_;
    { EpiQ E{(bf16_t*)(WSB + O_QB), (const float*)(WSB + O_RSQ), (const float*)(WSB + O_CSTAB)};
      pg8::gemm_phase<false>(wv, lds, (const bf16_t*)(WSB + O_Z) + 1024, 1536, (const bf16_t*)(WSB + O_WQT), 256, 256, 64, 3, E); }
    }
#endif
#if !(DIS & (1u << 5))
    for (int rep_ = 0; rep_ < ((REP >> 5) & 1u) + 1; ++rep_) { const int dry_ = rep_ < (int)((REP >> 5) & 1u); (void)dry_;
    { EpiK E{(bf16_t*)(WSB + O_KB), (const float*)(WSB + O_RSKV)};
      pg8::gemm_phase<false>(wv, lds, (const bf16_t*)(WSB + O_Z) + 1280, 1536, (const bf16_t*)(WSB + O_WKT), 256, 256, 64, 2, E, 192); }
    }
#endif
#if !(DIS & (1u << 6))
    for (int rep_ = 0; rep_ < ((REP >> 6) & 1u) + 1; ++rep_) { const int dry_ = rep_ < (int)((REP >> 6) & 1u); (void)dry_;
    { EpiColBf16<2> E{(bf16_t*)(WSB + O_VT), S, (const float*)(WSB + O_RSKV)};
      pg8::gemm_phase<false>(wv, lds, (const bf16_t*)(WSB + O_WVT), 256, (const bf16_t*)(WSB + O_Z) + 1280, 1536, 256, 2, 64, E, 64); }
    }
#endif
    GSYNC();
#if !(DIS & (1u << 7))
    for (int rep_ = 0; rep_ < ((REP >> 7) & 1u) + 1; ++rep_) { const int dry_ = rep_ < (int)((REP >> 7) & 1u); (void)dry_;
    phase_lru_s1(wv, getargs());
    }
#endif
    GSYNC();
#if !(DIS & (1u << 8))
    for (int rep_ = 0; rep_ < ((REP >> 8) & 1u) + 1; ++rep_) { const int dry_ = rep_ < (int)((REP >> 8) & 1u); (void)dry_;
    phase_lru_s3(wv, getargs());
    }
#endif
#if !(DIS & (1u << 9))
    for (int rep_ = 0; rep_ < ((REP >> 9) & 1u) + 1; ++rep_) { const int dry_ = rep_ < (int)((REP >> 9) & 1u); (void)dry_;
    phase_attn(wv, getargs(), lds);
    }
#endif
    GSYNC();
#if !(DIS & (1u << 10))
    for (int rep_ = 0; rep_ < ((REP >> 10) & 1u) + 1; ++rep_) { const int dry_ = rep_ < (int)((REP >> 10) & 1u); (void)dry_;
    { EpiRes E{getargs().in(0), HFP, XBP, RSS + 1 * S, dry_};
      pg8::gemm_phase<false>(wv, lds, (const bf16_t*)(WSB + O_MIX), 1024, (const bf16_t*)(WSB + O_WO1T), 1024, 1024, 64, 4, E); }
    }
#endif
    GSYNC();
#if !(DIS & (1u << 11))
    for (int rep_ = 0; rep_ < ((REP >> 11) & 1u) + 1; ++rep_) { const int dry_ = rep_ < (int)((REP >> 11) & 1u); (void)dry_;
    { EpiUp E{(bf16_t*)(WSB + O_ACT), RSS + 1 * S, getargs().in(24), getargs().in(25), lds + 131072};
      pg8::gemm_phase<true>(wv, lds, XBP, 1024, (const bf16_t*)(WSB + O_WUPT), 1024, 1024, 67, 22, E); }
    }
#endif
    GSYNC();
#if !(DIS & (1u << 12))
    for (int rep_ = 0; rep_ < ((REP >> 12) & 1u) + 1; ++rep_) { const int dry_ = rep_ < (int)((REP >> 12) & 1u); (void)dry_;
    { EpiRes E{HFP, HFP, XBP, RSS + 2 * S, dry_};
      pg8::gemm_phase<false>(wv, lds, (const bf16_t*)(WSB + O_ACT), 2816, (const bf16_t*)(WSB + O_WDNT), 2816, 2816, 64, 4, E); }
    }
#endif
    GSYNC();
#if !(DIS & (1u << 13))
    for (int rep_ = 0; rep_ < ((REP >> 13) & 1u) + 1; ++rep_) { const int dry_ = rep_ < (int)((REP >> 13) & 1u); (void)dry_;
    { EpiRowBf16<1> E{(bf16_t*)(WSB + O_QOK), 2048, RSS + 2 * S};
      pg8::gemm_phase<false>(wv, lds, XBP, 1024, (const bf16_t*)(WSB + O_WOINT), 1024, 1024, 64, 8, E); }
    }
#endif
#if !(DIS & (1u << 14))
    for (int rep_ = 0; rep_ < ((REP >> 14) & 1u) + 1; ++rep_) { const int dry_ = rep_ < (int)((REP >> 14) & 1u); (void)dry_;
    { EpiColBf16<1> E{(bf16_t*)(WSB + O_KVT), S, RSS + 2 * S};
      pg8::gemm_phase<false>(wv, lds, (const bf16_t*)(WSB + O_WOINT) + (size_t)1536 * 1024, 1024, XBP, 1024, 1024, 6, 64, E); }
    }
#endif
#if !(DIS & (1u << 15))
    for (int rep_ = 0; rep_ < ((REP >> 15) & 1u) + 1; ++rep_) { const int dry_ = rep_ < (int)((REP >> 15) & 1u); (void)dry_;
    phase_m_gates(wv, getargs(), lds);
    }
#endif
    GSYNC();
#if !(DIS & (1u << 16))
    for (int rep_ = 0; rep_ < ((REP >> 16) & 1u) + 1; ++rep_) { const int dry_ = rep_ < (int)((REP >> 16) & 1u); (void)dry_;
    phase_m_dc(wv, getargs());
    }
#endif
    GSYNC();
#if !(DIS & (1u << 22))
    for (int rep_ = 0; rep_ < ((REP >> 22) & 1u) + 1; ++rep_) { const int dry_ = rep_ < (int)((REP >> 22) & 1u); (void)dry_;
    phase_m_comb(wv, getargs(), lds, dry_);
    }
#endif
    GSYNC();
#if !(DIS & (1u << 17))
    for (int rep_ = 0; rep_ < ((REP >> 17) & 1u) + 1; ++rep_) { const int dry_ = rep_ < (int)((REP >> 17) & 1u); (void)dry_;
    phase_m_out(wv, getargs(), lds, dry_);
    }
#endif
    GSYNC();
#if !(DIS & (1u << 18))
    for (int rep_ = 0; rep_ < ((REP >> 18) & 1u) + 1; ++rep_) { const int dry_ = rep_ < (int)((REP >> 18) & 1u); (void)dry_;
    { EpiRes E{HFP, HFP, XBP, RSS + 3 * S, dry_};
      pg8::gemm_phase<false>(wv, lds, (const bf16_t*)(WSB + O_QOK) + 512, 2048, (const bf16_t*)(WSB + O_WO2T), 1024, 1024, 64, 4, E); }
    }
#endif
    GSYNC();
#if !(DIS & (1u << 19))
    for (int rep_ = 0; rep_ < ((REP >> 19) & 1u) + 1; ++rep_) { const int dry_ = rep_ < (int)((REP >> 19) & 1u); (void)dry_;
    { EpiUp E{(bf16_t*)(WSB + O_ACT), RSS + 3 * S, getargs().in(24) + 3 * 5632, getargs().in(25) + 5632, lds + 131072};
      pg8::gemm_phase<true>(wv, lds, XBP, 1024, (const bf16_t*)(WSB + O_WUPT + SZ_WUPT), 1024, 1024, 67, 22, E); }
    }
#endif
    GSYNC();
#if !(DIS & (1u << 20))
    for (int rep_ = 0; rep_ < ((REP >> 20) & 1u) + 1; ++rep_) { const int dry_ = rep_ < (int)((REP >> 20) & 1u); (void)dry_;
    { EpiRes E{HFP, HFP, XBP, RSS + 4 * S, dry_};
      pg8::gemm_phase<false>(wv, lds, (const bf16_t*)(WSB + O_ACT), 2816, (const bf16_t*)(WSB + O_WDNT + SZ_WDNT), 2816, 2816, 64, 4, E); }
    }
#endif
    GSYNC();
#if !(DIS & (1u << 21))
    for (int rep_ = 0; rep_ < ((REP >> 21) & 1u) + 1; ++rep_) { const int dry_ = rep_ < (int)((REP >> 21) & 1u); (void)dry_;
    phase_final(wv, getargs());
    }
#endif
    for (int i = 0; i < XSYNC; ++i) GSYNC();
}

extern "C" void kernel_launch(void* const* d_in, const int* in_sizes, int n_in, void* d_out, int out_size, void* d_ws, size_t ws_size, hipStream_t stream) {
    static int grid = 0;
    if (grid == 0) {
        if (n_in != 28 || out_size != S * 1024 || ws_size < WS_NEED) { fprintf(stderr, "kernel_launch: unexpected shapes (n_in %d out %d ws %zu need %zu)\n", n_in, out_size, ws_size, (size_t)WS_NEED); grid = -1; return; }
        int dev = 0, cus = 0, per_cu = 0;
        (void)hipGetDevice(&dev);
        (void)hipDeviceGetAttribute(&cus, hipDeviceAttributeMultiprocessorCount, dev);
        if (hipFuncSetAttribute((const void*)fwd_kernel, hipFuncAttributeMaxDynamicSharedMemorySize, LDS_BYTES) != hipSuccess) { fprintf(stderr, "kernel_launch: hipFuncSetAttribute failed\n"); grid = -1; return; }
        if (hipOccupancyMaxActiveBlocksPerMultiprocessor(&per_cu, (const void*)fwd_kernel, 512, LDS_BYTES) != hipSuccess || per_cu < 1) { fprintf(stderr, "kernel_launch: occupancy query says %d\n", per_cu); per_cu = 1; }
        (void)hipGetLastError();
        grid = cus * 1;
        if (grid > 256) grid = 256;
    }
    if (grid < 0) return;
    Args a{};
    for (int i = 0; i < 28; ++i) a.in[i] = (const float*)d_in[i];
    a.out = (float*)d_out; a.ws = (unsigned char*)d_ws;
    if (hipMemsetAsync((char*)d_ws + O_BAR, 0, BAR_BYTES, stream) != hipSuccess) { fprintf(stderr, "kernel_launch: memset failed\n"); return; }
    void* args[] = {&a};
    hipError_t e = hipLaunchCooperativeKernel((void*)fwd_kernel, dim3(grid), dim3(512), args, LDS_BYTES, stream);
    if (e != hipSuccess) fprintf(stderr, "kernel_launch: cooperative launch failed: %s (grid %d)\n", hipGetErrorString(e), grid);
}
```

Before: 1.797 ms.

## Keep residual stream in bf16 only, use fixed-point row sum-of-squares atomics

The fp32 residual copy in the output buffer is dropped: residual epilogues now read and write only the bf16 residual stream, and later consumers (gates, final norm) read bf16. The goal is to cut fp32 residual read/write traffic in each residual GEMM epilogue. Row sum-of-squares accumulators switch to 64-bit fixed-point integer atomics, which makes the accumulation deterministic. The workspace layout is reshuffled so that layer-0 weights alias the odd-layer scratch. Smaller tweaks are also included: a butterfly reduction in the gate phase, sqrt(1-a^2) in place of expm1, and a larger unroll. In exchange, the residual carried between layers is rounded to bf16 at every layer, which lowers accuracy.

```diff
diff --git a/kernel.hip b/kernel.hip
--- a/kernel.hip
+++ b/kernel.hip
@@ -20,20 +20,13 @@
 constexpr float EPS = 1e-6f;
 constexpr float LOG2E = 1.4426950408889634f;
 
-constexpr size_t O_W1T = 0;
-constexpr size_t O_WQT = O_W1T + (size_t)1536 * 1024 * 2;
-constexpr size_t O_WKT = O_WQT + (size_t)768 * 256 * 2;
-constexpr size_t O_WVT = O_WKT + (size_t)512 * 256 * 2;
-constexpr size_t O_WRIT = O_WVT + (size_t)512 * 256 * 2;
-constexpr size_t O_WO1T = O_WRIT + (size_t)1024 * 512 * 2;
-constexpr size_t O_WUPT = O_WO1T + (size_t)1024 * 1024 * 2;
-constexpr size_t SZ_WUPT = (size_t)5632 * 1024 * 2;
-constexpr size_t O_WDNT = O_WUPT + 2 * SZ_WUPT;
-constexpr size_t SZ_WDNT = (size_t)1024 * 2816 * 2;
-constexpr size_t O_WOINT = O_WDNT + 2 * SZ_WDNT;
+constexpr size_t SZ_WUPT = (size_t)5632 * 1024 * 2, SZ_WDNT = (size_t)1024 * 2816 * 2;
+constexpr size_t O_WUPT1 = 0;
+constexpr size_t O_WDNT1 = O_WUPT1 + SZ_WUPT;
+constexpr size_t O_WOINT = O_WDNT1 + SZ_WDNT;
 constexpr size_t O_WO2T = O_WOINT + (size_t)3072 * 1024 * 2;
 constexpr size_t O_ROWSS = O_WO2T + (size_t)1024 * 1024 * 2;
-constexpr size_t O_RSQ = O_ROWSS + (size_t)5 * S * 4;
+constexpr size_t O_RSQ = O_ROWSS + (size_t)5 * S * 8;
 constexpr size_t O_RSKV = O_RSQ + (size_t)S * 4;
 constexpr size_t O_CSTAB = O_RSKV + (size_t)S * 4;
 constexpr size_t O_CHA = O_CSTAB + (size_t)S * 32 * 4;
@@ -49,7 +42,16 @@
 constexpr size_t BAR_BYTES = 16384;
 constexpr size_t O_XB = O_BAR + BAR_BYTES;
 constexpr size_t XB_ROWS = 16648;
-constexpr size_t O_ARENA = O_XB + XB_ROWS * 2048;
+constexpr size_t O_L0W = O_XB + XB_ROWS * 2048;
+constexpr size_t O_W1T = O_L0W;
+constexpr size_t O_WQT = O_W1T + (size_t)1536 * 1024 * 2;
+constexpr size_t O_WKT = O_WQT + (size_t)768 * 256 * 2;
+constexpr size_t O_WVT = O_WKT + (size_t)512 * 256 * 2;
+constexpr size_t O_WRIT = O_WVT + (size_t)512 * 256 * 2;
+constexpr size_t O_WO1T = O_WRIT + (size_t)1024 * 512 * 2;
+constexpr size_t O_WUPT0 = O_WO1T + (size_t)1024 * 1024 * 2;
+constexpr size_t O_WDNT0 = O_WUPT0 + SZ_WUPT;
+constexpr size_t O_ARENA = O_WDNT0 + SZ_WDNT;
 constexpr size_t O_Z = O_ARENA;
 constexpr size_t O_XC = O_Z + (size_t)S * 1536 * 2;
 constexpr size_t O_QB = O_XC + (size_t)S * 512 * 2;
@@ -59,13 +61,12 @@
 constexpr size_t O_END0 = O_MIX + (size_t)S * 1024 * 2;
 constexpr size_t O_ACT = O_ARENA;
 constexpr size_t O_RI = O_XB;
-constexpr size_t O_CST = O_XB;
+constexpr size_t O_CST = O_L0W;
 constexpr size_t O_QOK = O_CST + (size_t)256 * 4 * 256 * 128 * 2;
 constexpr size_t O_KVT = O_QOK + (size_t)S * 2048 * 2;
 constexpr size_t O_END1 = O_KVT + (size_t)1536 * S * 2;
 constexpr size_t WS_NEED = (O_END0 > O_END1 ? O_END0 : O_END1);
 static_assert(WS_NEED <= (size_t)268435456, "workspace");
-static_assert(O_QOK >= O_ARENA, "QOK must not overlap XB");
 static_assert(O_ACT + (size_t)(S + 240) * 2816 * 2 <= (size_t)268435456, "act");
 
 constexpr int LDS_BYTES = 147456;
@@ -81,7 +82,7 @@
     DI const float* in(int i) const { return p->in[i]; } DI float* out() const { return p->out; } DI unsigned char* ws() const { return p->ws; } };
 DI unsigned pk2(float lo, float hi) { f32x2 v = {lo, hi}; bf16x2_t b = __builtin_convertvector(v, bf16x2_t); return __builtin_bit_cast(unsigned, b); }
 DI bf16_t f2bf(float f) { return (bf16_t)(pk2(f, 0.f) & 0xffffu); }
-DI int ltid(int wv) { asm volatile("" : "+s"(wv)); int l = __builtin_amdgcn_mbcnt_hi(~0u, __builtin_amdgcn_mbcnt_lo(~0u, 0u)); return wv * 64 + l; }
+DI int ltid(int wv) { asm volatile("" : "+s"(wv)); int l = __builtin_amdgcn_mbcnt_hi(~0u, __builtin_amdgcn_mbcnt_lo(~0u, 0u)); asm volatile("" : "+v"(l)); return wv * 64 + l; }
 DI int lbid() { int t = blockIdx.x; asm volatile("" : "+s"(t)); return t; }
 DI float bf2f(bf16_t b) { return __uint_as_float(((unsigned)b) << 16); }
 DI float bflo(unsigned u) { return __uint_as_float(u << 16); }
@@ -94,7 +95,9 @@
 DI float fexp(float x) { return __builtin_amdgcn_exp2f(x * LOG2E); }
 DI float sigmoidf_(float x) { return __builtin_amdgcn_rcpf(1.f + fexp(-x)); }
 DI int crow(int r, int hi) { return (r & 3) + 8 * (r >> 2) + 4 * hi; }
-DI float rs_from_ss(float ss) { return rsqrtf(ss * (1.f / 1024.f) + EPS); }
+typedef unsigned long long u64;
+DI float rs_from_ss(u64 ssq) { return rsqrtf((float)ssq * (1.f / (1048576.f * 1024.f)) + EPS); }
+DI u64 ss_to_fix(float ss) { return (u64)(ss * 1048576.f); }
 
 namespace pg8 {
 constexpr int BM = 256, BK = 64, HALF = 128, HTB = HALF * BK * 2, STAGE_BYTES = 8 * HTB, NXCD = 8, WGM = 8;
@@ -216,14 +219,14 @@
 typedef f32x4 AccT[2][2][4][2];
 
 template <int SMODE> struct EpiRowBf16 {
-    bf16_t* O; int ldc; const float* sc;
+    bf16_t* O; int ldc; const void* sc;
     DI void operator()(const AccT& acc, const Unit& u, int wr, int wc, int fr, int fq) const {
         const int row0 = u.pm * 256 + wr * 64 + fr, col0 = u.pn * 256 + wc * 32 + 8 * fq;
 #pragma unroll
         for (int ai = 0; ai < 2; ++ai)
 #pragma unroll
             for (int m = 0; m < 4; ++m) { const int row = row0 + ai * 128 + m * 16;
-                float s = 1.f; if (SMODE == 1) s = rs_from_ss(sc[row]); if (SMODE == 2) s = sc[row];
+                float s = 1.f; if (SMODE == 1) s = rs_from_ss(((const u64*)sc)[row]); if (SMODE == 2) s = ((const float*)sc)[row];
                 bf16_t* rowp = O + (size_t)row * ldc + col0;
 #pragma unroll
                 for (int bj = 0; bj < 2; ++bj) { const f32x4 v0 = acc[ai][bj][m][0] * s, v1 = acc[ai][bj][m][1] * s;
@@ -232,13 +235,13 @@
     }
 };
 template <int SMODE> struct EpiColBf16 {
-    bf16_t* O; int ldc; const float* sc;
+    bf16_t* O; int ldc; const void* sc;
     DI void operator()(const AccT& acc, const Unit& u, int wr, int wc, int fr, int fq) const {
         const int row0 = u.pm * 256 + wr * 64 + fr, col0 = u.pn * 256 + wc * 32 + 8 * fq;
 #pragma unroll
         for (int bj = 0; bj < 2; ++bj) { float s[8];
 #pragma unroll
-            for (int j = 0; j < 8; ++j) { const float x = sc[col0 + bj * 128 + j]; s[j] = (SMODE == 1) ? rs_from_ss(x) : x; }
+            for (int j = 0; j < 8; ++j) s[j] = (SMODE == 1) ? rs_from_ss(((const u64*)sc)[col0 + bj * 128 + j]) : ((const float*)sc)[col0 + bj * 128 + j];
 #pragma unroll
             for (int ai = 0; ai < 2; ++ai)
 #pragma unroll
@@ -285,8 +288,8 @@
                     *(u32x4*)(KB + ((size_t)h * S + t) * 96 + d) = w; } }
     }
 };
-struct EpiRes {
-    const float* res; float* HF; bf16_t* XB; float* rowss; int dry;
+template <bool RESBF> struct EpiRes {
+    const float* res; bf16_t* XB; u64* rowss; int dry;
     DI void operator()(const AccT& acc, const Unit& u, int wr, int wc, int fr, int fq) const {
         const int row0 = u.pm * 256 + wr * 64 + fr, col0 = u.pn * 256 + wc * 32 + 8 * fq;
 #pragma unroll
@@ -295,14 +298,15 @@
             for (int m = 0; m < 4; ++m) { const int t = row0 + ai * 128 + m * 16; float ss = 0.f;
 #pragma unroll
                 for (int bj = 0; bj < 2; ++bj) { const size_t o = (size_t)t * 1024 + col0 + bj * 128;
-                    const f32x4 r0 = *(const f32x4*)(res + o), r1 = *(const f32x4*)(res + o + 4);
+                    f32x4 r0, r1;
+                    if (RESBF) { const u32x4 rb = *(const u32x4*)(XB + o); r0 = (f32x4){bflo(rb.x), bfhi(rb.x), bflo(rb.y), bfhi(rb.y)}; r1 = (f32x4){bflo(rb.z), bfhi(rb.z), bflo(rb.w), bfhi(rb.w)}; }
+                    else { r0 = *(const f32x4*)(res + o); r1 = *(const f32x4*)(res + o + 4); }
                     const f32x4 v0 = acc[ai][bj][m][0] + r0, v1 = acc[ai][bj][m][1] + r1;
-                    if (!dry) { *(f32x4*)(HF + o) = v0; *(f32x4*)(HF + o + 4) = v1; }
                     u32x4 w; w.x = pk2(v0[0], v0[1]); w.y = pk2(v0[2], v0[3]); w.z = pk2(v1[0], v1[1]); w.w = pk2(v1[2], v1[3]);
                     if (!dry) *(u32x4*)(XB + o) = w;
                     ss += v0[0] * v0[0] + v0[1] * v0[1] + v0[2] * v0[2] + v0[3] * v0[3] + v1[0] * v1[0] + v1[1] * v1[1] + v1[2] * v1[2] + v1[3] * v1[3]; }
                 ss += __shfl_xor(ss, 16); ss += __shfl_xor(ss, 32);
-                if (fq == 0 && !dry) atomicAdd(rowss + t, ss); }
+                if (fq == 0 && !dry) atomicAdd(rowss + t, ss_to_fix(ss)); }
     }
 };
 DI float dpp_prev1(float cur, float prevm) {
@@ -314,7 +318,7 @@
     return __builtin_bit_cast(float, __builtin_amdgcn_update_dpp(o, __builtin_bit_cast(int, cur), 0x112, 0xf, 0xf, false));
 }
 struct EpiUp {
-    bf16_t* ACT; const float* rowss; const float* cw; const float* cb; LAS unsigned char* plds;
+    bf16_t* ACT; const u64* rowss; const float* cw; const float* cb; LAS unsigned char* plds;
     DI void operator()(const AccT& acc, const Unit& u, int wr, int wc, int fr, int fq) const {
         const int cl = u.pn * 128 + wc * 32 + 8 * fq;
         LAS float* P = (LAS float*)(plds + (wr * 4 + wc) * 1024);
@@ -406,14 +410,14 @@
     { FWRI f{a.in(6), a.in(8)}; tr_items(f, 512, 1024, (bf16_t*)(ws + O_WRIT), scr, gw, NGW, lane, cum); }
     { FWP f{a.in(15), 1024}; tr_items(f, 1024, 1024, (bf16_t*)(ws + O_WO1T), scr, gw, NGW, lane, cum); }
     for (int l = 0; l < 2; ++l) {
-        { FWUP f{a.in(23) + (size_t)l * 1024 * 5632, a.in(22) + l * 1024}; tr_items(f, 1024, 5632, (bf16_t*)(ws + O_WUPT + l * SZ_WUPT), scr, gw, NGW, lane, cum); }
-        { FWP f{a.in(26) + (size_t)l * 2816 * 1024, 1024}; tr_items(f, 2816, 1024, (bf16_t*)(ws + O_WDNT + l * SZ_WDNT), scr, gw, NGW, lane, cum); }
+        { FWUP f{a.in(23) + (size_t)l * 1024 * 5632, a.in(22) + l * 1024}; tr_items(f, 1024, 5632, (bf16_t*)(ws + (l ? O_WUPT1 : O_WUPT0)), scr, gw, NGW, lane, cum); }
+        { FWP f{a.in(26) + (size_t)l * 2816 * 1024, 1024}; tr_items(f, 2816, 1024, (bf16_t*)(ws + (l ? O_WDNT1 : O_WDNT0)), scr, gw, NGW, lane, cum); }
     }
     { FWOIN f{a.in(17), a.in(16)}; tr_items(f, 1024, 3072, (bf16_t*)(ws + O_WOINT), scr, gw, NGW, lane, cum); }
     { FWP f{a.in(21), 1024}; tr_items(f, 1024, 1024, (bf16_t*)(ws + O_WO2T), scr, gw, NGW, lane, cum); }
     }
     if (parts & 2) {
-    const float* x = a.in(0); bf16_t* XB = (bf16_t*)(ws + O_XB) + 2 * 1024; float* rowss = (float*)(ws + O_ROWSS);
+    const float* x = a.in(0); bf16_t* XB = (bf16_t*)(ws + O_XB) + 2 * 1024; u64* rowss = (u64*)(ws + O_ROWSS);
 #pragma unroll 4
     for (int t = gw; t < S; t += NGW) {
         float ss = 0.f;
@@ -422,8 +426,8 @@
             ss += v[0] * v[0] + v[1] * v[1] + v[2] * v[2] + v[3] * v[3];
             u32x2 w; w.x = pk2(v[0], v[1]); w.y = pk2(v[2], v[3]); *(u32x2*)(XB + (size_t)t * 1024 + j * 256 + lane * 4) = w; }
         ss = wave_sum(ss);
-        if (lane == 0) rowss[t] = ss;
-        if (lane >= 1 && lane < 5) rowss[(size_t)lane * S + t] = 0.f;
+        if (lane == 0) rowss[t] = ss_to_fix(ss);
+        if (lane >= 1 && lane < 5) rowss[(size_t)lane * S + t] = 0ull;
     }
     }
     if (parts & 4) {
@@ -475,7 +479,7 @@
     const float r = sigmoidf_(rpre), ig = sigmoidf_(ipre);
     const float la = -sp8 * r;
     av = fexp(la);
-    uv = sqrtf(fmaxf(-expm1f(2.f * la), 0.f)) * (ig * xc);
+    uv = __builtin_amdgcn_sqrtf(fmaxf(1.f - av * av, 0.f)) * (ig * xc);
 }
 DI void phase_lru_s1(int wv, const ArgP a) {
     unsigned char* ws = a.ws(); const int ch = ltid(wv);
@@ -500,7 +504,7 @@
     const float sp8 = 8.f * log1pf(expf(-lam));
     for (int c = blockIdx.x; c < 256; c += gridDim.x) {
         float H = 0.f;
-#pragma unroll 8
+#pragma unroll 16
         for (int cc = 0; cc < c; ++cc) H = CHA[cc * 512 + ch] * H + CHH[cc * 512 + ch];
 #pragma unroll 4
         for (int i = 0; i < 64; ++i) { const size_t t = (size_t)c * 64 + i;
@@ -625,7 +629,7 @@
 
 DI void phase_m_gates(int wv, const ArgP a, LAS unsigned char* lds) {
     unsigned char* ws = a.ws(); const int tid = ltid(wv), wave = tid >> 6, lane = tid & 63;
-    const float* HF = a.out(); const float* rowss = (const float*)(ws + O_ROWSS) + 2 * S;
+    const bf16_t* XBr = (const bf16_t*)(ws + O_XB) + 2 * 1024; const u64* rowss = (const u64*)(ws + O_ROWSS) + 2 * S;
     const float* Wg = a.in(17); const float* gn = a.in(16);
     LAS float* wgs = (LAS float*)lds;
     LAS float* pre = (LAS float*)(lds + 32768);
@@ -640,14 +644,20 @@
 #pragma unroll
             for (int j = 0; j < 8; ++j) acc[j] = 0.f;
 #pragma unroll
-            for (int jj = 0; jj < 4; ++jj) { const int k0 = jj * 256 + lane * 4; const f32x4 hv = *(const f32x4*)(HF + (size_t)t * 1024 + k0);
+            for (int jj = 0; jj < 4; ++jj) { const int k0 = jj * 256 + lane * 4; const u32x2 hb = *(const u32x2*)(XBr + (size_t)t * 1024 + k0); const f32x4 hv = {bflo(hb.x), bfhi(hb.x), bflo(hb.y), bfhi(hb.y)};
 #pragma unroll
                 for (int kk = 0; kk < 4; ++kk) { const f32x4 w0 = *(const LAS f32x4*)(wgs + (k0 + kk) * 8), w1 = *(const LAS f32x4*)(wgs + (k0 + kk) * 8 + 4);
                     acc[0] += hv[kk] * w0[0]; acc[1] += hv[kk] * w0[1]; acc[2] += hv[kk] * w0[2]; acc[3] += hv[kk] * w0[3];
                     acc[4] += hv[kk] * w1[0]; acc[5] += hv[kk] * w1[1]; acc[6] += hv[kk] * w1[2]; acc[7] += hv[kk] * w1[3]; } }
             const float rs = rs_from_ss(rowss[t]);
-#pragma unroll
-            for (int j = 0; j < 8; ++j) { const float v = wave_sum(acc[j]) * rs; if (lane == j) pre[(wave * 8 + i) * 8 + j] = v; }
+            { const bool b5 = lane & 32, b4 = lane & 16, b3 = lane & 8;
+#pragma unroll
+              for (int j = 0; j < 4; ++j) { const float snd = b5 ? acc[j] : acc[j + 4], kp = b5 ? acc[j + 4] : acc[j]; acc[j] = kp + __shfl_xor(snd, 32); }
+#pragma unroll
+              for (int j = 0; j < 2; ++j) { const float snd = b4 ? acc[j] : acc[j + 2], kp = b4 ? acc[j + 2] : acc[j]; acc[j] = kp + __shfl_xor(snd, 16); }
+              { const float snd = b3 ? acc[0] : acc[1], kp = b3 ? acc[1] : acc[0]; acc[0] = kp + __shfl_xor(snd, 8); }
+              acc[0] += __shfl_xor(acc[0], 4); acc[0] += __shfl_xor(acc[0], 2); acc[0] += __shfl_xor(acc[0], 1);
+              if ((lane & 7) == 0) pre[(wave * 8 + i) * 8 + (b5 ? 4 : 0) + (b4 ? 2 : 0) + (b3 ? 1 : 0)] = acc[0] * rs; }
         }
         __syncthreads();
         if (wave < 4) { const int h = wave; const float bi = a.in(18)[h], bfg = a.in(19)[h];
@@ -821,10 +831,11 @@
 }
 
 DI void phase_final(int wv, const ArgP a) {
-    float* out = a.out(); const float* rowss = (const float*)(a.ws() + O_ROWSS) + 4 * S; const float* g = a.in(27);
-    for (size_t e = (size_t)blockIdx.x * 512 + ltid(wv); e < (size_t)S * 256; e += (size_t)gridDim.x * 512) { const int t = (int)(e >> 8), c = (int)(e & 255) * 4;
-        const float rs = rs_from_ss(rowss[t]); f32x4 v = *(f32x4*)(out + (size_t)t * 1024 + c); const f32x4 gg = *(const f32x4*)(g + c);
-        v = v * rs * gg; *(f32x4*)(out + (size_t)t * 1024 + c) = v; }
+    float* out = a.out(); const u64* rowss = (const u64*)(a.ws() + O_ROWSS) + 4 * S; const float* g = a.in(27); const bf16_t* XBr = (const bf16_t*)(a.ws() + O_XB) + 2 * 1024;
+    for (size_t e = (size_t)blockIdx.x * 512 + ltid(wv); e < (size_t)S * 128; e += (size_t)gridDim.x * 512) { const int t = (int)(e >> 7), c = (int)(e & 127) * 8;
+        const float rs = rs_from_ss(rowss[t]); const u32x4 hb = *(const u32x4*)(XBr + (size_t)t * 1024 + c); const f32x4 g0 = *(const f32x4*)(g + c), g1 = *(const f32x4*)(g + c + 4);
+        const f32x4 v0 = (f32x4){bflo(hb.x), bfhi(hb.x), bflo(hb.y), bfhi(hb.y)} * rs * g0, v1 = (f32x4){bflo(hb.z), bfhi(hb.z), bflo(hb.w), bfhi(hb.w)} * rs * g1;
+        *(f32x4*)(out + (size_t)t * 1024 + c) = v0; *(f32x4*)(out + (size_t)t * 1024 + c + 4) = v1; }
 }
 
 #ifndef DIS
@@ -893,7 +904,7 @@
 DI ArgP getargs() { ArgP r; r.p = (const __attribute__((address_space(4))) Args*)__builtin_amdgcn_kernarg_segment_ptr(); asm volatile("" : "+s"(r.p)); return r; }
 #define WSB (getargs().ws())
 #define XBP ((bf16_t*)(getargs().ws() + O_XB) + 2 * 1024)
-#define RSS ((float*)(getargs().ws() + O_ROWSS))
+#define RSS ((u64*)(getargs().ws() + O_ROWSS))
 #define HFP (getargs().out())
 __global__ void __launch_bounds__(512, 2) fwd_kernel(Args a_unused) {
     extern __shared__ __attribute__((aligned(16))) unsigned char shm[];
@@ -968,7 +979,7 @@
     GSYNC();
 #if !(DIS & (1u << 10))
     for (int rep_ = 0; rep_ < ((REP >> 10) & 1u) + 1; ++rep_) { const int dry_ = rep_ < (int)((REP >> 10) & 1u); (void)dry_;
-    { EpiRes E{getargs().in(0), HFP, XBP, RSS + 1 * S, dry_};
+    { EpiRes<false> E{getargs().in(0), XBP, RSS + 1 * S, dry_};
       pg8::gemm_phase<false>(wv, lds, (const bf16_t*)(WSB + O_MIX), 1024, (const bf16_t*)(WSB + O_WO1T), 1024, 1024, 64, 4, E); }
     }
 #endif
@@ -976,14 +987,14 @@
 #if !(DIS & (1u << 11))
     for (int rep_ = 0; rep_ < ((REP >> 11) & 1u) + 1; ++rep_) { const int dry_ = rep_ < (int)((REP >> 11) & 1u); (void)dry_;
     { EpiUp E{(bf16_t*)(WSB + O_ACT), RSS + 1 * S, getargs().in(24), getargs().in(25), lds + 131072};
-      pg8::gemm_phase<true>(wv, lds, XBP, 1024, (const bf16_t*)(WSB + O_WUPT), 1024, 1024, 67, 22, E); }
+      pg8::gemm_phase<true>(wv, lds, XBP, 1024, (const bf16_t*)(WSB + O_WUPT0), 1024, 1024, 67, 22, E); }
     }
 #endif
     GSYNC();
 #if !(DIS & (1u << 12))
     for (int rep_ = 0; rep_ < ((REP >> 12) & 1u) + 1; ++rep_) { const int dry_ = rep_ < (int)((REP >> 12) & 1u); (void)dry_;
-    { EpiRes E{HFP, HFP, XBP, RSS + 2 * S, dry_};
-      pg8::gemm_phase<false>(wv, lds, (const bf16_t*)(WSB + O_ACT), 2816, (const bf16_t*)(WSB + O_WDNT), 2816, 2816, 64, 4, E); }
+    { EpiRes<true> E{nullptr, XBP, RSS + 2 * S, dry_};
+      pg8::gemm_phase<false>(wv, lds, (const bf16_t*)(WSB + O_ACT), 2816, (const bf16_t*)(WSB + O_WDNT0), 2816, 2816, 64, 4, E); }
     }
 #endif
     GSYNC();
@@ -1025,7 +1036,7 @@
     GSYNC();
 #if !(DIS & (1u << 18))
     for (int rep_ = 0; rep_ < ((REP >> 18) & 1u) + 1; ++rep_) { const int dry_ = rep_ < (int)((REP >> 18) & 1u); (void)dry_;
-    { EpiRes E{HFP, HFP, XBP, RSS + 3 * S, dry_};
+    { EpiRes<true> E{nullptr, XBP, RSS + 3 * S, dry_};
       pg8::gemm_phase<false>(wv, lds, (const bf16_t*)(WSB + O_QOK) + 512, 2048, (const bf16_t*)(WSB + O_WO2T), 1024, 1024, 64, 4, E); }
     }
 #endif
@@ -1033,14 +1044,14 @@
 #if !(DIS & (1u << 19))
     for (int rep_ = 0; rep_ < ((REP >> 19) & 1u) + 1; ++rep_) { const int dry_ = rep_ < (int)((REP >> 19) & 1u); (void)dry_;
     { EpiUp E{(bf16_t*)(WSB + O_ACT), RSS + 3 * S, getargs().in(24) + 3 * 5632, getargs().in(25) + 5632, lds + 131072};
-      pg8::gemm_phase<true>(wv, lds, XBP, 1024, (const bf16_t*)(WSB + O_WUPT + SZ_WUPT), 1024, 1024, 67, 22, E); }
+      pg8::gemm_phase<true>(wv, lds, XBP, 1024, (const bf16_t*)(WSB + O_WUPT1), 1024, 1024, 67, 22, E); }
     }
 #endif
     GSYNC();
 #if !(DIS & (1u << 20))
     for (int rep_ = 0; rep_ < ((REP >> 20) & 1u) + 1; ++rep_) { const int dry_ = rep_ < (int)((REP >> 20) & 1u); (void)dry_;
-    { EpiRes E{HFP, HFP, XBP, RSS + 4 * S, dry_};
-      pg8::gemm_phase<false>(wv, lds, (const bf16_t*)(WSB + O_ACT), 2816, (const bf16_t*)(WSB + O_WDNT + SZ_WDNT), 2816, 2816, 64, 4, E); }
+    { EpiRes<true> E{nullptr, XBP, RSS + 4 * S, dry_};
+      pg8::gemm_phase<false>(wv, lds, (const bf16_t*)(WSB + O_ACT), 2816, (const bf16_t*)(WSB + O_WDNT1), 2816, 2816, 64, 4, E); }
     }
 #endif
     GSYNC();
```

Result: faster. 1.695 ms (-5.7%).
